# Kernel optimization log

Hardware: AMD Instinct MI355X
Metric: run time of the kernel (lower is better)

## Reference

```python
"""Hybrid bidirectional diffusion / flow-matching backbone: one inference step for two request groups that share weights.

Layer i uses token mixer (i mod 3): 0 = bidirectional chunked gated DeltaNet, 1 = multi-head latent attention
(low-rank KV, decoupled rotary key), 2 = grouped-query attention with QK-norm and 2-D axial rotary positions.
Every layer is followed by a squared-ReLU MLP. Each sub-layer is pre-RMSNorm + adaLN (shift, scale, gate from
SiLU(cond) @ w_mod + b_mod). Context tokens use the learned vector c_ctx as cond and read only context tokens;
latent tokens use c and read all context tokens plus all latent tokens. Context carries no position.

Inputs:
  x_prompt (BATCH, SEQ, D_MODEL)            context tokens of new requests (group i)
  x_sample (DEC_BATCH, DEC_SEQ, D_MODEL)    noisy latent tokens on a grid of width GRID_W (group ii)
  state_gdn_fwd, state_gdn_bwd (DEC_BATCH, N_LAYERS_A, H_A, DK_A, DV_A)   final context scan states per direction
  cache_mla_ckv   (DEC_BATCH, N_LAYERS_B, PAST_LEN, KV_LORA)               normalised compressed context KV
  cache_mla_krope (DEC_BATCH, N_LAYERS_B, PAST_LEN, ROPE_B)                shared decoupled context key (unrotated)
  cache_gqa_k, cache_gqa_v (DEC_BATCH, N_LAYERS_C, PAST_LEN, KVH_C, HD_C)  context keys (QK-normed) / values
  c (DEC_BATCH, D_MODEL), c_ctx (D_MODEL,), then the weights.
Returns the tuple
  (y_prompt (BATCH, SEQ, D_MODEL), y_sample (DEC_BATCH, DEC_SEQ, D_MODEL),
   state_gdn_fwd (BATCH, N_LAYERS_A, H_A, DK_A, DV_A), state_gdn_bwd (same),
   cache_mla_ckv (BATCH, N_LAYERS_B, SEQ, KV_LORA), cache_mla_krope (BATCH, N_LAYERS_B, SEQ, ROPE_B),
   cache_gqa_k (BATCH, N_LAYERS_C, SEQ, KVH_C, HD_C), cache_gqa_v (same)).
"""
import math
import jax
import jax.numpy as jnp
from jax import lax

D_MODEL = 1024
BATCH = 16
SEQ = 256
DEPTH = 4
DEC_BATCH = 8
DEC_SEQ = 2048
PAST_LEN = 512

GRID_W = 64
N_MIXERS = 3
N_LAYERS_A = (DEPTH + 2) // N_MIXERS
N_LAYERS_B = (DEPTH + 1) // N_MIXERS
N_LAYERS_C = DEPTH // N_MIXERS
D_FF = 4 * D_MODEL
N_MOD = 6
EPS = 1e-6
ROPE_THETA = 10000.0
Q_BLOCK = 128
H_A = 8
DK_A = 128
DV_A = 128
WK_A = H_A * DK_A
WV_A = H_A * DV_A
CONV_K = 3
CHUNK = 64
H_B = 8
Q_LORA = 384
KV_LORA = 256
NOPE_B = 128
ROPE_B = 64
V_B = 128
H_C = 8
KVH_C = 2
HD_C = 128


def rms_norm(x, g):
    xf = x.astype(jnp.float32)
    y = xf * lax.rsqrt(jnp.mean(xf * xf, axis=-1, keepdims=True) + EPS)
    return (y * g.astype(jnp.float32)).astype(x.dtype)


def l2_norm(x):
    xf = x.astype(jnp.float32)
    return (xf * lax.rsqrt(jnp.sum(xf * xf, axis=-1, keepdims=True) + EPS)).astype(x.dtype)


def adaln(cond, w_mod, b_mod):
    m = jax.nn.silu(cond) @ w_mod + b_mod
    return jnp.split(m[:, None, :], N_MOD, axis=-1)


def modulated_norm(x, g, shift, scale):
    return rms_norm(x, g) * (1 + scale) + shift


def sq_relu_mlp(h, w_in, w_out):
    return jnp.square(jax.nn.relu(h @ w_in)) @ w_out


def grid_positions(rows):
    row = jnp.repeat(jnp.arange(rows, dtype=jnp.float32), GRID_W)
    col = jnp.tile(jnp.arange(GRID_W, dtype=jnp.float32), rows)
    return row, col


def rope_1d(x, pos):
    half = x.shape[-1] // 2
    freqs = ROPE_THETA ** (-jnp.arange(half, dtype=jnp.float32) / half)
    ang = pos[:, None] * freqs[None, :]
    cos = jnp.cos(ang)[None, :, None, :]
    sin = jnp.sin(ang)[None, :, None, :]
    x1 = x[..., :half].astype(jnp.float32)
    x2 = x[..., half:].astype(jnp.float32)
    return jnp.concatenate([x1 * cos - x2 * sin, x1 * sin + x2 * cos], axis=-1).astype(x.dtype)


def axial_rope(x, row_pos, col_pos):
    half = x.shape[-1] // 2
    return jnp.concatenate([rope_1d(x[..., :half], row_pos), rope_1d(x[..., half:], col_pos)], axis=-1)


def block_attention(q, k, v):
    b, sq, h, dk = q.shape
    hk, dv = k.shape[2], v.shape[-1]
    grp = h // hk
    scale = dk ** -0.5
    qb = jnp.moveaxis(q.reshape(b, sq // Q_BLOCK, Q_BLOCK, hk, grp, dk), 1, 0)

    def one_block(q_blk):
        s = jnp.einsum('bqkgd,bskd->bkgqs', q_blk, k, preferred_element_type=jnp.float32) * scale
        p = jax.nn.softmax(s, axis=-1).astype(v.dtype)
        return jnp.einsum('bkgqs,bskd->bqkgd', p, v)

    o = lax.map(one_block, qb)
    return jnp.moveaxis(o, 0, 1).reshape(b, sq, h, dv)


def centred_depthwise_conv(x, w):
    pad = (CONV_K - 1) // 2
    return lax.conv_general_dilated(x, w[:, None, :].astype(x.dtype), window_strides=(1,),
                                    padding=[(pad, pad)], dimension_numbers=('NWC', 'WIO', 'NWC'),
                                    feature_group_count=x.shape[-1])


def gated_delta_chunked(q, k, v, g, beta, s0):
    '''Gated delta rule S_t = a_t (I - b_t k_t k_t^T) S_{t-1} + b_t k_t v_t^T, o_t = S_t^T q_t, in chunks.
    q, k (B, S, H, DK); v (B, S, H, DV); g = log a, beta (B, S, H); s0 (B, H, DK, DV).'''
    f32 = jnp.float32
    b, n_tok, h, _ = q.shape
    dv = v.shape[-1]
    n = n_tok // CHUNK

    def chunks(t):
        t = t.astype(f32).reshape((b, n, CHUNK, h) + t.shape[3:])
        return jnp.moveaxis(t, 3, 1)

    qc, kc, vc, gc, bc = map(chunks, (q, k, v, g, beta))
    gcum = jnp.cumsum(gc, axis=-1)
    idx = jnp.arange(CHUNK)
    incl = idx[:, None] >= idx[None, :]
    strict = idx[:, None] > idx[None, :]
    decay = jnp.exp(jnp.where(incl, gcum[..., :, None] - gcum[..., None, :], -jnp.inf))
    kb = kc * bc[..., None]
    a_mat = jnp.where(strict, jnp.einsum('bhncd,bhnmd->bhncm', kb, kc) * decay, 0.0)
    lower = a_mat + jnp.eye(CHUNK, dtype=f32)
    rhs = jnp.concatenate([vc * bc[..., None], kb * jnp.exp(gcum)[..., None]], axis=-1)
    sol = lax.linalg.triangular_solve(lower, rhs, left_side=True, lower=True, unit_diagonal=True)
    u, w = sol[..., :dv], sol[..., dv:]
    qk = jnp.einsum('bhncd,bhnmd->bhncm', qc, kc) * decay
    q_dec = qc * jnp.exp(gcum)[..., None]
    k_dec = kc * jnp.exp(gcum[..., -1:] - gcum)[..., None]
    g_tot = jnp.exp(gcum[..., -1])
    xs = tuple(jnp.moveaxis(t, 2, 0) for t in (u, w, qk, q_dec, k_dec, g_tot))

    def step(state, xs_i):
        u_i, w_i, qk_i, qd_i, kd_i, gt_i = xs_i
        v_new = u_i - jnp.einsum('bhcd,bhde->bhce', w_i, state)
        o_i = jnp.einsum('bhcd,bhde->bhce', qd_i, state) + jnp.einsum('bhcm,bhme->bhce', qk_i, v_new)
        state = state * gt_i[..., None, None] + jnp.einsum('bhcd,bhce->bhde', kd_i, v_new)
        return state, o_i

    s_fin, o = lax.scan(step, s0.astype(f32), xs)
    o = jnp.transpose(o, (1, 0, 3, 2, 4)).reshape(b, n_tok, h, dv)
    return o.astype(v.dtype), s_fin


def gdn_mixer(h, p, s0_fwd, s0_bwd):
    w_in, conv_w, a_log, dt_bias, out_norm, w_out = p
    b, s, _ = h.shape
    proj = h @ w_in
    n_qkv = 2 * WK_A + WV_A
    qkv = jax.nn.silu(centred_depthwise_conv(proj[..., :n_qkv], conv_w))
    z = proj[..., n_qkv:n_qkv + WV_A]
    gb = proj[..., n_qkv + WV_A:].astype(jnp.float32).reshape(b, s, 2, 2, H_A)
    q = l2_norm(qkv[..., :WK_A].reshape(b, s, H_A, DK_A)) * (DK_A ** -0.5)
    k = l2_norm(qkv[..., WK_A:2 * WK_A].reshape(b, s, H_A, DK_A))
    v = qkv[..., 2 * WK_A:].reshape(b, s, H_A, DV_A)
    g = -jnp.exp(a_log.astype(jnp.float32)) * jax.nn.softplus(gb[:, :, 0] + dt_bias.astype(jnp.float32))
    beta = jax.nn.sigmoid(gb[:, :, 1])
    o_f, s_f = gated_delta_chunked(q, k, v, g[:, :, 0], beta[:, :, 0], s0_fwd)
    rev = lambda t: jnp.flip(t, axis=1)
    o_b, s_b = gated_delta_chunked(rev(q), rev(k), rev(v), rev(g[:, :, 1]), rev(beta[:, :, 1]), s0_bwd)
    o = rms_norm(o_f + rev(o_b), out_norm) * jax.nn.silu(z).reshape(b, s, H_A, DV_A)
    return o.reshape(b, s, WV_A) @ w_out, s_f, s_b


def mla_project(h, p):
    w_down, q_lat_g, kv_lat_g, w_uq, w_ukv, qn_nope, qn_rope, kn_nope, kn_rope, w_out = p
    b, s, _ = h.shape
    proj = h @ w_down
    cq = rms_norm(proj[..., :Q_LORA], q_lat_g)
    ckv = rms_norm(proj[..., Q_LORA:Q_LORA + KV_LORA], kv_lat_g)
    k_rope = rms_norm(proj[..., Q_LORA + KV_LORA:], kn_rope)
    q = (cq @ w_uq).reshape(b, s, H_B, NOPE_B + ROPE_B)
    return rms_norm(q[..., :NOPE_B], qn_nope), rms_norm(q[..., NOPE_B:], qn_rope), ckv, k_rope


def mla_keys_values(ckv, k_rope, p):
    w_ukv, kn_nope = p[4], p[7]
    b, s, _ = ckv.shape
    kv = (ckv @ w_ukv).reshape(b, s, H_B, NOPE_B + V_B)
    k_nope = rms_norm(kv[..., :NOPE_B], kn_nope)
    k_rope_h = jnp.broadcast_to(k_rope[:, :, None, :], (b, s, H_B, ROPE_B))
    return jnp.concatenate([k_nope, k_rope_h], axis=-1), kv[..., NOPE_B:]


def mla_context(h, p):
    b, s, _ = h.shape
    q_nope, q_rope, ckv, k_rope = mla_project(h, p)
    k, v = mla_keys_values(ckv, k_rope, p)
    o = block_attention(jnp.concatenate([q_nope, q_rope], axis=-1), k, v)
    return o.reshape(b, s, H_B * V_B) @ p[9], ckv, k_rope


def mla_latent(h, ckv_ctx, krope_ctx, row_pos, col_pos, p):
    b, s, _ = h.shape
    q_nope, q_rope, ckv, k_rope = mla_project(h, p)
    q_rope = axial_rope(q_rope, row_pos, col_pos)
    k_rope = axial_rope(k_rope[:, :, None, :], row_pos, col_pos)[:, :, 0]
    k_lat, v_lat = mla_keys_values(ckv, k_rope, p)
    k_ctx, v_ctx = mla_keys_values(ckv_ctx, krope_ctx, p)
    o = block_attention(jnp.concatenate([q_nope, q_rope], axis=-1),
                        jnp.concatenate([k_ctx, k_lat], axis=1), jnp.concatenate([v_ctx, v_lat], axis=1))
    return o.reshape(b, s, H_B * V_B) @ p[9]


def gqa_project(h, p):
    w_in, q_g, k_g, _ = p
    b, s, _ = h.shape
    proj = h @ w_in
    q = rms_norm(proj[..., :H_C * HD_C].reshape(b, s, H_C, HD_C), q_g)
    k = rms_norm(proj[..., H_C * HD_C:(H_C + KVH_C) * HD_C].reshape(b, s, KVH_C, HD_C), k_g)
    v = proj[..., (H_C + KVH_C) * HD_C:].reshape(b, s, KVH_C, HD_C)
    return q, k, v


def gqa_context(h, p):
    b, s, _ = h.shape
    q, k, v = gqa_project(h, p)
    o = block_attention(q, k, v)
    return o.reshape(b, s, H_C * HD_C) @ p[3], k, v


def gqa_latent(h, k_ctx, v_ctx, row_pos, col_pos, p):
    b, s, _ = h.shape
    q, k, v = gqa_project(h, p)
    q = axial_rope(q, row_pos, col_pos)
    k = axial_rope(k, row_pos, col_pos)
    o = block_attention(q, jnp.concatenate([k_ctx, k], axis=1), jnp.concatenate([v_ctx, v], axis=1))
    return o.reshape(b, s, H_C * HD_C) @ p[3]


def setup_inputs(seed: int = 0) -> dict:
    key = jax.random.key(seed)
    keys = iter(jax.random.split(key, 64))
    f32 = jnp.float32
    d = D_MODEL

    def normal(shape, scale):
        return scale * jax.random.normal(next(keys), shape, f32)

    def gain(shape):
        return 1.0 + 0.05 * jax.random.normal(next(keys), shape, f32)

    a_log = jnp.log(jax.random.uniform(next(keys), (N_LAYERS_A, 2, H_A), f32, 1.0, 16.0))
    dt = jnp.exp(jax.random.uniform(next(keys), (N_LAYERS_A, 2, H_A), f32, math.log(1e-3), math.log(1e-1)))
    dt_bias = dt + jnp.log(-jnp.expm1(-dt))
    return {
        'x_prompt': normal((BATCH, SEQ, d), 1.0),
        'x_sample': normal((DEC_BATCH, DEC_SEQ, d), 1.0),
        'state_gdn_fwd': normal((DEC_BATCH, N_LAYERS_A, H_A, DK_A, DV_A), 0.2),
        'state_gdn_bwd': normal((DEC_BATCH, N_LAYERS_A, H_A, DK_A, DV_A), 0.2),
        'cache_mla_ckv': normal((DEC_BATCH, N_LAYERS_B, PAST_LEN, KV_LORA), 1.0),
        'cache_mla_krope': normal((DEC_BATCH, N_LAYERS_B, PAST_LEN, ROPE_B), 1.0),
        'cache_gqa_k': normal((DEC_BATCH, N_LAYERS_C, PAST_LEN, KVH_C, HD_C), 1.0),
        'cache_gqa_v': normal((DEC_BATCH, N_LAYERS_C, PAST_LEN, KVH_C, HD_C), 1.0),
        'c': normal((DEC_BATCH, d), 1.0),
        'c_ctx': normal((d,), 1.0),
        'norm_mix': gain((DEPTH, d)),
        'norm_mlp': gain((DEPTH, d)),
        'w_mod': normal((DEPTH, d, N_MOD * d), 0.5 * d ** -0.5),
        'b_mod': normal((DEPTH, N_MOD * d), 0.02),
        'w_mlp_in': normal((DEPTH, d, D_FF), d ** -0.5),
        'w_mlp_out': normal((DEPTH, D_FF, d), D_FF ** -0.5),
        'gdn_w_in': normal((N_LAYERS_A, d, 2 * WK_A + 2 * WV_A + 4 * H_A), d ** -0.5),
        'gdn_conv': normal((N_LAYERS_A, CONV_K, 2 * WK_A + WV_A), CONV_K ** -0.5),
        'gdn_a_log': a_log,
        'gdn_dt_bias': dt_bias,
        'gdn_out_norm': gain((N_LAYERS_A, DV_A)),
        'gdn_w_out': normal((N_LAYERS_A, WV_A, d), WV_A ** -0.5),
        'mla_w_down': normal((N_LAYERS_B, d, Q_LORA + KV_LORA + ROPE_B), d ** -0.5),
        'mla_q_lat_norm': gain((N_LAYERS_B, Q_LORA)),
        'mla_kv_lat_norm': gain((N_LAYERS_B, KV_LORA)),
        'mla_w_uq': normal((N_LAYERS_B, Q_LORA, H_B * (NOPE_B + ROPE_B)), Q_LORA ** -0.5),
        'mla_w_ukv': normal((N_LAYERS_B, KV_LORA, H_B * (NOPE_B + V_B)), KV_LORA ** -0.5),
        'mla_qn_nope': gain((N_LAYERS_B, NOPE_B)),
        'mla_qn_rope': gain((N_LAYERS_B, ROPE_B)),
        'mla_kn_nope': gain((N_LAYERS_B, NOPE_B)),
        'mla_kn_rope': gain((N_LAYERS_B, ROPE_B)),
        'mla_w_out': normal((N_LAYERS_B, H_B * V_B, d), (H_B * V_B) ** -0.5),
        'gqa_w_in': normal((N_LAYERS_C, d, (H_C + 2 * KVH_C) * HD_C), d ** -0.5),
        'gqa_q_norm': gain((N_LAYERS_C, HD_C)),
        'gqa_k_norm': gain((N_LAYERS_C, HD_C)),
        'gqa_w_out': normal((N_LAYERS_C, H_C * HD_C, d), (H_C * HD_C) ** -0.5),
    }


def reference(x_prompt, x_sample, state_gdn_fwd, state_gdn_bwd, cache_mla_ckv, cache_mla_krope, cache_gqa_k,
              cache_gqa_v, c, c_ctx, norm_mix, norm_mlp, w_mod, b_mod, w_mlp_in, w_mlp_out, gdn_w_in, gdn_conv,
              gdn_a_log, gdn_dt_bias, gdn_out_norm, gdn_w_out, mla_w_down, mla_q_lat_norm, mla_kv_lat_norm,
              mla_w_uq, mla_w_ukv, mla_qn_nope, mla_qn_rope, mla_kn_nope, mla_kn_rope, mla_w_out, gqa_w_in,
              gqa_q_norm, gqa_k_norm, gqa_w_out):
    rows = x_sample.shape[1] // GRID_W
    row_pos, col_pos = grid_positions(rows)
    xp, xs = x_prompt, x_sample
    bp = x_prompt.shape[0]
    cond_ctx = c_ctx[None, :]
    gdn_f, gdn_b, mla_c, mla_r, gqa_k, gqa_v = [], [], [], [], [], []
    for i in range(DEPTH):
        kind, j = i % N_MIXERS, i // N_MIXERS
        mp = adaln(cond_ctx, w_mod[i], b_mod[i])
        ms = adaln(c, w_mod[i], b_mod[i])
        hp = modulated_norm(xp, norm_mix[i], mp[0], mp[1])
        hs = modulated_norm(xs, norm_mix[i], ms[0], ms[1])
        if kind == 0:
            p = (gdn_w_in[j], gdn_conv[j], gdn_a_log[j], gdn_dt_bias[j], gdn_out_norm[j], gdn_w_out[j])
            zero = jnp.zeros((bp, H_A, DK_A, DV_A), jnp.float32)
            op, s_f, s_b = gdn_mixer(hp, p, zero, zero)
            os_, _, _ = gdn_mixer(hs, p, state_gdn_fwd[:, j], state_gdn_bwd[:, j])
            gdn_f.append(s_f)
            gdn_b.append(s_b)
        elif kind == 1:
            p = (mla_w_down[j], mla_q_lat_norm[j], mla_kv_lat_norm[j], mla_w_uq[j], mla_w_ukv[j],
                 mla_qn_nope[j], mla_qn_rope[j], mla_kn_nope[j], mla_kn_rope[j], mla_w_out[j])
            op, ckv, kr = mla_context(hp, p)
            os_ = mla_latent(hs, cache_mla_ckv[:, j], cache_mla_krope[:, j], row_pos, col_pos, p)
            mla_c.append(ckv)
            mla_r.append(kr)
        else:
            p = (gqa_w_in[j], gqa_q_norm[j], gqa_k_norm[j], gqa_w_out[j])
            op, kc, vc = gqa_context(hp, p)
            os_ = gqa_latent(hs, cache_gqa_k[:, j], cache_gqa_v[:, j], row_pos, col_pos, p)
            gqa_k.append(kc)
            gqa_v.append(vc)
        xp = xp + mp[2] * op
        xs = xs + ms[2] * os_
        hp = modulated_norm(xp, norm_mlp[i], mp[3], mp[4])
        hs = modulated_norm(xs, norm_mlp[i], ms[3], ms[4])
        xp = xp + mp[5] * sq_relu_mlp(hp, w_mlp_in[i], w_mlp_out[i])
        xs = xs + ms[5] * sq_relu_mlp(hs, w_mlp_in[i], w_mlp_out[i])
    dt = x_prompt.dtype
    new_gdn_fwd = jnp.stack(gdn_f, axis=1).astype(dt)
    new_gdn_bwd = jnp.stack(gdn_b, axis=1).astype(dt)
    new_mla_ckv = jnp.stack(mla_c, axis=1).astype(dt)
    new_mla_krope = jnp.stack(mla_r, axis=1).astype(dt)
    new_gqa_k = jnp.stack(gqa_k, axis=1).astype(dt)
    new_gqa_v = jnp.stack(gqa_v, axis=1).astype(dt)
    return (xp, xs, new_gdn_fwd, new_gdn_bwd, new_mla_ckv, new_mla_krope, new_gqa_k, new_gqa_v)
```

## Files before the change

### kernel.hip

```cpp
#include <hip/hip_runtime.h>
#include <hip/hip_cooperative_groups.h>
#include <cstdio>
namespace cg = cooperative_groups;

typedef unsigned short u16;
typedef __attribute__((ext_vector_type(8))) short bf16x8;
typedef __attribute__((ext_vector_type(4))) short bf16x4;
typedef __attribute__((ext_vector_type(4))) float f32x4;
typedef __attribute__((ext_vector_type(4))) unsigned u32x4;
typedef __attribute__((ext_vector_type(2))) unsigned u32x2;

#define DI __device__ __forceinline__

constexpr int NTOK = 20480;
constexpr int NPROMPT = 4096;
constexpr float EPS = 1e-6f;

constexpr size_t WS_MODS = 0;
constexpr size_t MODS_BYTES = 4ull * 9 * 6144 * 4;
constexpr size_t WS_BAR = 917504;
constexpr size_t WS_ROPE = 1048576;
constexpr size_t WS_WMIX = 1114112;
constexpr size_t WS_WMLP = 14090240;
constexpr size_t WS_HBUF = 30867456;
constexpr size_t WS_OBUF = 72810496;
constexpr size_t WS_R    = 114753536;
constexpr size_t R_ABUF = 0;
constexpr size_t R_PROJ = 0;
constexpr size_t R_VBUF = 167772160;
constexpr size_t R_TBUF = 209715200;
constexpr size_t R_GBUF = 251658240;
constexpr size_t R_GCB  = 254279680;
constexpr size_t R_BETA = 255590400;
constexpr size_t R_DPROJ = 0;
constexpr size_t R_Q    = 0;
constexpr size_t R_CQ   = 62914560;
constexpr size_t R_CKV  = 78643200;
constexpr size_t R_KM   = 91226112;
constexpr size_t R_VTM  = 166723584;
constexpr size_t R_KG   = 41943040;
constexpr size_t R_VTG  = 54525952;
constexpr size_t WM_IN = 0;
constexpr size_t WM_OUT = 4325376;
constexpr size_t WM_UQ = 5373952;
constexpr size_t WM_UKV = 5963776;
constexpr size_t O_SF = 20971520, O_SB = 25165824, O_CKV = 29360128, O_KR = 30408704, O_GK = 30670848, O_GV = 31719424;

struct P {
  const float* in[36];
  float* out;
  char* ws;
};

typedef __attribute__((ext_vector_type(2))) float f32x2_t;
typedef __attribute__((ext_vector_type(2))) __bf16 bf16x2_t;
DI u16 f2bf(float x) { return __builtin_bit_cast(u16, (__bf16)x); }
DI float bf2f(u16 h) { return __uint_as_float(((unsigned)h) << 16); }
DI unsigned pack2(float a, float b) { f32x2_t v; v[0] = a; v[1] = b; return __builtin_bit_cast(unsigned, __builtin_convertvector(v, bf16x2_t)); }
DI float bflo(unsigned w) { return __uint_as_float(w << 16); }
DI float bfhi(unsigned w) { return __uint_as_float(w & 0xffff0000u); }
DI f32x4 mma(bf16x8 a, bf16x8 b, f32x4 c) { return __builtin_amdgcn_mfma_f32_16x16x32_bf16(a, b, c, 0, 0, 0); }
DI bf16x8 pack8(f32x4 a, f32x4 b) {
  u32x4 p; p[0] = pack2(a[0], a[1]); p[1] = pack2(a[2], a[3]); p[2] = pack2(b[0], b[1]); p[3] = pack2(b[2], b[3]);
  return __builtin_bit_cast(bf16x8, p);
}
DI bf16x8 ld8(const u16* p) { return *(const bf16x8*)p; }
DI bf16x8 ld44(const u16* p0, const u16* p1) {
  u32x2 a = *(const u32x2*)p0; u32x2 b = *(const u32x2*)p1;
  u32x4 r; r[0] = a[0]; r[1] = a[1]; r[2] = b[0]; r[3] = b[1];
  return __builtin_bit_cast(bf16x8, r);
}
DI void st4bf(u16* p, float a, float b, float c, float d) { u32x2 v; v[0] = pack2(a, b); v[1] = pack2(c, d); *(u32x2*)p = v; }
DI float wave_sum(float v) {
  v += __shfl_xor(v, 1); v += __shfl_xor(v, 2); v += __shfl_xor(v, 4); v += __shfl_xor(v, 8); v += __shfl_xor(v, 16); v += __shfl_xor(v, 32);
  return v;
}
DI float sum_g(float v) { v += __shfl_xor(v, 16); v += __shfl_xor(v, 32); return v; }
DI int opaque_tid() { int t = threadIdx.x; asm volatile("" : "+v"(t)); return t; }
DI int opaque_bid() { int t = __builtin_amdgcn_readfirstlane((int)blockIdx.x); asm volatile("" : "+s"(t)); return t; }
DI char* opaque_ptr(char* q) {
  unsigned lo = __builtin_amdgcn_readfirstlane((unsigned)(size_t)q), hi = __builtin_amdgcn_readfirstlane((unsigned)((size_t)q >> 32));
  asm volatile("" : "+s"(lo), "+s"(hi));
  return (char*)(((size_t)hi << 32) | (size_t)lo);
}
DI int cond_of(int t) { return t < NPROMPT ? 0 : 1 + ((t - NPROMPT) >> 11); }
DI int kvrow_of_tok(int t) { return t < NPROMPT ? t : NPROMPT + ((t - NPROMPT) >> 11) * 2560 + 512 + ((t - NPROMPT) & 2047); }

template <int NI, class Epi>
DI void gemm_tile(const u16* __restrict__ A, int lda, const u16* __restrict__ Bt, int ldb, int K, int m0, int n0, u16* smem, Epi& epi) {
  constexpr int MI = 16 / NI;
  constexpr int WN = 8 / NI;
  const int tid = opaque_tid(), lane = tid & 63, wid = tid >> 6, l15 = lane & 15, g = lane >> 4;
  const int wm = wid / WN, wn = wid % WN;
  u16* sA = smem; u16* sB = smem + 128 * 64;
  f32x4 acc[MI][NI];
#pragma unroll
  for (int mi = 0; mi < MI; ++mi)
#pragma unroll
    for (int ni = 0; ni < NI; ++ni) { acc[mi][ni][0] = 0.f; acc[mi][ni][1] = 0.f; acc[mi][ni][2] = 0.f; acc[mi][ni][3] = 0.f; }
  const int lrow = tid >> 3, lkc = (tid & 7) * 8;
  const int wofs = lrow * 64 + (((tid & 7) ^ ((lrow >> 1) & 7)) * 8);
  const int rsw = (l15 >> 1) & 7;
  const int rofs0 = l15 * 64 + ((g ^ rsw) * 8), rofs1 = l15 * 64 + (((4 + g) ^ rsw) * 8);
  const u16* pa = A + (size_t)(m0 + lrow) * lda + lkc;
  const u16* pb = Bt + (size_t)(n0 + lrow) * ldb + lkc;
  u32x4 ra[2][4], rb[2][4];
  const int nk = K >> 6;
#pragma unroll
  for (int i = 0; i < 4; ++i) { ra[0][i] = *(const u32x4*)(pa + (size_t)i * 32 * lda); rb[0][i] = *(const u32x4*)(pb + (size_t)i * 32 * ldb); }
#pragma unroll
  for (int i = 0; i < 4; ++i) { ra[1][i] = *(const u32x4*)(pa + (size_t)i * 32 * lda + 64); rb[1][i] = *(const u32x4*)(pb + (size_t)i * 32 * ldb + 64); }
  for (int kt = 0; kt < nk; kt += 2) {
#pragma unroll
    for (int half = 0; half < 2; ++half) {
      __syncthreads();
#pragma unroll
      for (int i = 0; i < 4; ++i) { *(u32x4*)(sA + wofs + i * 32 * 64) = ra[half][i]; *(u32x4*)(sB + wofs + i * 32 * 64) = rb[half][i]; }
      __syncthreads();
      if (kt + half + 2 < nk) {
        const int ko = (kt + half + 2) * 64;
#pragma unroll
        for (int i = 0; i < 4; ++i) { ra[half][i] = *(const u32x4*)(pa + (size_t)i * 32 * lda + ko); rb[half][i] = *(const u32x4*)(pb + (size_t)i * 32 * ldb + ko); }
      }
#pragma unroll
      for (int ks = 0; ks < 2; ++ks) {
        const int ro = ks ? rofs1 : rofs0;
        bf16x8 af[MI], bfv[NI];
#pragma unroll
        for (int mi = 0; mi < MI; ++mi) af[mi] = ld8(sA + (wm * MI * 16 + mi * 16) * 64 + ro);
#pragma unroll
        for (int ni = 0; ni < NI; ++ni) bfv[ni] = ld8(sB + (wn * NI * 16 + ni * 16) * 64 + ro);
#pragma unroll
        for (int mi = 0; mi < MI; ++mi)
#pragma unroll
          for (int ni = 0; ni < NI; ++ni) acc[mi][ni] = mma(bfv[ni], af[mi], acc[mi][ni]);
      }
    }
  }
  epi.template run<MI, NI>(acc, m0 + wm * MI * 16, n0 + wn * NI * 16, l15, g);
}

struct EpiResid {
  const float* xin; float* xout; const float* gate;
  template <int MI, int NI> DI void run(f32x4 (&acc)[MI][NI], int mr, int nc, int l15, int g) {
#pragma unroll
    for (int mi = 0; mi < MI; ++mi)
#pragma unroll
      for (int ni = 0; ni < NI; ++ni) {
        const int m = mr + mi * 16 + l15, n = nc + ni * 16 + g * 4;
        const float4 xi = *(const float4*)(xin + (size_t)m * 1024 + n);
        const float4 gt = *(const float4*)(gate + n);
        float4 o; o.x = xi.x + gt.x * acc[mi][ni][0]; o.y = xi.y + gt.y * acc[mi][ni][1]; o.z = xi.z + gt.z * acc[mi][ni][2]; o.w = xi.w + gt.w * acc[mi][ni][3];
        *(float4*)(xout + (size_t)m * 1024 + n) = o;
      }
  }
};
struct EpiGdnIn {
  u16* proj; float* gbuf;
  template <int MI, int NI> DI void run(f32x4 (&acc)[MI][NI], int mr, int nc, int l15, int g) {
#pragma unroll
    for (int mi = 0; mi < MI; ++mi)
#pragma unroll
      for (int ni = 0; ni < NI; ++ni) {
        const int m = mr + mi * 16 + l15, n = nc + ni * 16 + g * 4;
        if (n < 4096) st4bf(proj + (size_t)m * 4096 + n, acc[mi][ni][0], acc[mi][ni][1], acc[mi][ni][2], acc[mi][ni][3]);
        else if (n < 4128) { float4 o; o.x = acc[mi][ni][0]; o.y = acc[mi][ni][1]; o.z = acc[mi][ni][2]; o.w = acc[mi][ni][3]; *(float4*)(gbuf + (size_t)m * 32 + (n - 4096)) = o; }
      }
  }
};
struct EpiMlpIn {
  u16* abuf;
  template <int MI, int NI> DI void run(f32x4 (&acc)[MI][NI], int mr, int nc, int l15, int g) {
#pragma unroll
    for (int mi = 0; mi < MI; ++mi)
#pragma unroll
      for (int ni = 0; ni < NI; ++ni) {
        const int m = mr + mi * 16 + l15, n = nc + ni * 16 + g * 4;
        float a = fmaxf(acc[mi][ni][0], 0.f), b = fmaxf(acc[mi][ni][1], 0.f), c = fmaxf(acc[mi][ni][2], 0.f), d = fmaxf(acc[mi][ni][3], 0.f);
        st4bf(abuf + (size_t)m * 4096 + n, a * a, b * b, c * c, d * d);
      }
  }
};
struct EpiF32 {
  float* dst; int ld;
  template <int MI, int NI> DI void run(f32x4 (&acc)[MI][NI], int mr, int nc, int l15, int g) {
#pragma unroll
    for (int mi = 0; mi < MI; ++mi)
#pragma unroll
      for (int ni = 0; ni < NI; ++ni) {
        const int m = mr + mi * 16 + l15, n = nc + ni * 16 + g * 4;
        float4 o; o.x = acc[mi][ni][0]; o.y = acc[mi][ni][1]; o.z = acc[mi][ni][2]; o.w = acc[mi][ni][3];
        *(float4*)(dst + (size_t)m * ld + n) = o;
      }
  }
};

DI void rope128(f32x4 (&v)[8], int rowp, int colp, int g, const float* cosT, const float* sinT) {
#pragma unroll
  for (int hf = 0; hf < 2; ++hf) {
    const int pos = hf ? colp : rowp;
#pragma unroll
    for (int a = 0; a < 2; ++a) {
      const int n1 = hf * 4 + a, n2 = n1 + 2;
      const float4 cs = *(const float4*)(cosT + pos * 32 + a * 16 + g * 4);
      const float4 sn = *(const float4*)(sinT + pos * 32 + a * 16 + g * 4);
      const float c4[4] = {cs.x, cs.y, cs.z, cs.w}, s4[4] = {sn.x, sn.y, sn.z, sn.w};
#pragma unroll
      for (int j = 0; j < 4; ++j) { const float x1 = v[n1][j], x2 = v[n2][j]; v[n1][j] = x1 * c4[j] - x2 * s4[j]; v[n2][j] = x1 * s4[j] + x2 * c4[j]; }
    }
  }
}
DI void rope64(f32x4* v, int rowp, int colp, int g, const float* cosT, const float* sinT) {
#pragma unroll
  for (int hf = 0; hf < 2; ++hf) {
    const int pos = hf ? colp : rowp;
    const int n1 = hf * 2, n2 = n1 + 1;
    const float4 cs = *(const float4*)(cosT + pos * 16 + g * 4);
    const float4 sn = *(const float4*)(sinT + pos * 16 + g * 4);
    const float c4[4] = {cs.x, cs.y, cs.z, cs.w}, s4[4] = {sn.x, sn.y, sn.z, sn.w};
#pragma unroll
    for (int j = 0; j < 4; ++j) { const float x1 = v[n1][j], x2 = v[n2][j]; v[n1][j] = x1 * c4[j] - x2 * s4[j]; v[n2][j] = x1 * s4[j] + x2 * c4[j]; }
  }
}

struct EpiGqaIn {
  u16* Q; u16* Kb; u16* Vt; const float* qg; const float* kg; const float* cosT; const float* sinT; float* out;
  template <int MI, int NI> DI void run(f32x4 (&acc)[MI][NI], int mr, int nc, int l15, int g) {
    const int nt = nc >> 7;
#pragma unroll
    for (int mi = 0; mi < MI; ++mi) {
      const int m = mr + mi * 16 + l15;
      const bool prompt = m < NPROMPT;
      const int s = prompt ? (m & 255) : ((m - NPROMPT) & 2047);
      const int rowp = s >> 6, colp = s & 63;
      const int kvrow = kvrow_of_tok(m);
      if (nt < 10) {
        float ss = 0.f;
#pragma unroll
        for (int ni = 0; ni < NI; ++ni)
#pragma unroll
          for (int j = 0; j < 4; ++j) ss += acc[mi][ni][j] * acc[mi][ni][j];
        ss = sum_g(ss);
        const float rs = rsqrtf(ss * (1.f / 128.f) + EPS);
        const float* gn = nt < 8 ? qg : kg;
#pragma unroll
        for (int ni = 0; ni < NI; ++ni) {
          const float4 gv = *(const float4*)(gn + ni * 16 + g * 4);
          acc[mi][ni][0] *= rs * gv.x; acc[mi][ni][1] *= rs * gv.y; acc[mi][ni][2] *= rs * gv.z; acc[mi][ni][3] *= rs * gv.w;
        }
        if (nt >= 8 && prompt) {
#pragma unroll
          for (int ni = 0; ni < NI; ++ni) { float4 o; o.x = acc[mi][ni][0]; o.y = acc[mi][ni][1]; o.z = acc[mi][ni][2]; o.w = acc[mi][ni][3]; *(float4*)(out + O_GK + (size_t)m * 256 + (nt - 8) * 128 + ni * 16 + g * 4) = o; }
        }
        if (!prompt) rope128(acc[mi], rowp, colp, g, cosT, sinT);
        u16* dst = nt < 8 ? Q + (size_t)m * 1024 + nt * 128 : Kb + (size_t)kvrow * 256 + (nt - 8) * 128;
#pragma unroll
        for (int ni = 0; ni < NI; ++ni) st4bf(dst + ni * 16 + g * 4, acc[mi][ni][0], acc[mi][ni][1], acc[mi][ni][2], acc[mi][ni][3]);
      } else {
        const int kvh = nt - 10;
        if (prompt) {
#pragma unroll
          for (int ni = 0; ni < NI; ++ni) { float4 o; o.x = acc[mi][ni][0]; o.y = acc[mi][ni][1]; o.z = acc[mi][ni][2]; o.w = acc[mi][ni][3]; *(float4*)(out + O_GV + (size_t)m * 256 + kvh * 128 + ni * 16 + g * 4) = o; }
        }
        size_t base; int kvlen, pos;
        if (prompt) { base = (size_t)(m >> 8) * 256 * 256; kvlen = 256; pos = m & 255; }
        else { const int b = (m - NPROMPT) >> 11; base = (size_t)(NPROMPT + b * 2560) * 256; kvlen = 2560; pos = 512 + s; }
#pragma unroll
        for (int ni = 0; ni < NI; ++ni)
#pragma unroll
          for (int j = 0; j < 4; ++j) Vt[base + (size_t)(kvh * 128 + ni * 16 + g * 4 + j) * kvlen + pos] = f2bf(acc[mi][ni][j]);
      }
    }
  }
};
struct EpiMlaUq {
  u16* Q; const float* gnope; const float* grope; const float* cosT; const float* sinT;
  template <int MI, int NI> DI void run(f32x4 (&acc)[MI][NI], int mr, int nc, int l15, int g) {
    const int nt = nc >> 7;
#pragma unroll
    for (int mi = 0; mi < MI; ++mi) {
      const int m = mr + mi * 16 + l15;
      const bool prompt = m < NPROMPT;
      const int s = prompt ? (m & 255) : ((m - NPROMPT) & 2047);
      const int rowp = s >> 6, colp = s & 63;
      if (nt < 8) {
        float ss = 0.f;
#pragma unroll
        for (int ni = 0; ni < NI; ++ni)
#pragma unroll
          for (int j = 0; j < 4; ++j) ss += acc[mi][ni][j] * acc[mi][ni][j];
        ss = sum_g(ss);
        const float rs = rsqrtf(ss * (1.f / 128.f) + EPS);
#pragma unroll
        for (int ni = 0; ni < NI; ++ni) {
          const float4 gv = *(const float4*)(gnope + ni * 16 + g * 4);
          st4bf(Q + (size_t)m * 1536 + nt * 192 + ni * 16 + g * 4, acc[mi][ni][0] * rs * gv.x, acc[mi][ni][1] * rs * gv.y, acc[mi][ni][2] * rs * gv.z, acc[mi][ni][3] * rs * gv.w);
        }
      } else {
#pragma unroll
        for (int hh = 0; hh < 2; ++hh) {
          const int h = (nt - 8) * 2 + hh;
          float ss = 0.f;
#pragma unroll
          for (int ni = 0; ni < 4; ++ni)
#pragma unroll
            for (int j = 0; j < 4; ++j) ss += acc[mi][hh * 4 + ni][j] * acc[mi][hh * 4 + ni][j];
          ss = sum_g(ss);
          const float rs = rsqrtf(ss * (1.f / 64.f) + EPS);
#pragma unroll
          for (int ni = 0; ni < 4; ++ni) {
            const float4 gv = *(const float4*)(grope + ni * 16 + g * 4);
            acc[mi][hh * 4 + ni][0] *= rs * gv.x; acc[mi][hh * 4 + ni][1] *= rs * gv.y; acc[mi][hh * 4 + ni][2] *= rs * gv.z; acc[mi][hh * 4 + ni][3] *= rs * gv.w;
          }
          if (!prompt) rope64(&acc[mi][hh * 4], rowp, colp, g, cosT, sinT);
#pragma unroll
          for (int ni = 0; ni < 4; ++ni)
            st4bf(Q + (size_t)m * 1536 + h * 192 + 128 + ni * 16 + g * 4, acc[mi][hh * 4 + ni][0], acc[mi][hh * 4 + ni][1], acc[mi][hh * 4 + ni][2], acc[mi][hh * 4 + ni][3]);
        }
      }
    }
  }
};
struct EpiMlaUkv {
  u16* Kb; u16* Vt; const float* gnope;
  template <int MI, int NI> DI void run(f32x4 (&acc)[MI][NI], int mr, int nc, int l15, int g) {
    const int nt = nc >> 7, h = nt >> 1;
#pragma unroll
    for (int mi = 0; mi < MI; ++mi) {
      const int m = mr + mi * 16 + l15;
      if ((nt & 1) == 0) {
        float ss = 0.f;
#pragma unroll
        for (int ni = 0; ni < NI; ++ni)
#pragma unroll
          for (int j = 0; j < 4; ++j) ss += acc[mi][ni][j] * acc[mi][ni][j];
        ss = sum_g(ss);
        const float rs = rsqrtf(ss * (1.f / 128.f) + EPS);
#pragma unroll
        for (int ni = 0; ni < NI; ++ni) {
          const float4 gv = *(const float4*)(gnope + ni * 16 + g * 4);
          st4bf(Kb + (size_t)m * 1536 + h * 192 + ni * 16 + g * 4, acc[mi][ni][0] * rs * gv.x, acc[mi][ni][1] * rs * gv.y, acc[mi][ni][2] * rs * gv.z, acc[mi][ni][3] * rs * gv.w);
        }
      } else {
        size_t base; int kvlen, pos;
        if (m < NPROMPT) { base = (size_t)(m >> 8) * 256 * 1024; kvlen = 256; pos = m & 255; }
        else { const int r = m - NPROMPT; const int b = r / 2560; base = (size_t)(NPROMPT + b * 2560) * 1024; kvlen = 2560; pos = r - b * 2560; }
#pragma unroll
        for (int ni = 0; ni < NI; ++ni)
#pragma unroll
          for (int j = 0; j < 4; ++j) Vt[base + (size_t)(h * 128 + ni * 16 + g * 4 + j) * kvlen + pos] = f2bf(acc[mi][ni][j]);
      }
    }
  }
};

DI void convert_tile(const float* __restrict__ W, int K, int N, u16* __restrict__ Bt, int tile, int perm, float* sT) {
  const int nkt = K >> 6;
  const int kt = tile % nkt, nt = tile / nkt;
  const int k0 = kt * 64, n0 = nt * 64;
  const int tid = opaque_tid();
  __syncthreads();
  {
    const int n = tid & 63, kq = tid >> 6;
    int nd = n0 + n, ns = nd;
    if (perm == 1) { if (nd < 1024) ns = (nd >> 7) * 192 + (nd & 127); else { const int x = nd - 1024; ns = (x >> 6) * 192 + 128 + (x & 63); } }
    const bool ok = nd < N;
#pragma unroll
    for (int r = 0; r < 16; ++r) { const int k = r * 4 + kq; sT[k * 65 + n] = ok ? W[(size_t)(k0 + k) * N + ns] : 0.f; }
  }
  __syncthreads();
  {
    const int n = tid >> 2, kq = (tid & 3) * 16;
    u32x4 a, b;
#pragma unroll
    for (int e = 0; e < 4; ++e) { a[e] = pack2(sT[(kq + 2 * e) * 65 + n], sT[(kq + 2 * e + 1) * 65 + n]); b[e] = pack2(sT[(kq + 8 + 2 * e) * 65 + n], sT[(kq + 9 + 2 * e) * 65 + n]); }
    u16* dst = Bt + (size_t)(n0 + n) * K + k0 + kq;
    *(u32x4*)dst = a; *(u32x4*)(dst + 8) = b;
  }
}

DI void norm_rows(const P& p, int layer, bool from_input, int item, const float* gnorm, int shift_idx, int scale_idx) {
  const int tidn = opaque_tid();
  char* const ws = opaque_ptr(p.ws);
  const int lane = tidn & 63, wid = tidn >> 6;
  const int t = item * 4 + wid;
  const float* x = from_input ? (t < NPROMPT ? p.in[0] + (size_t)t * 1024 : p.in[1] + (size_t)(t - NPROMPT) * 1024) : p.out + (size_t)t * 1024;
  const float* mods = (const float*)(ws + WS_MODS) + ((size_t)layer * 9 + cond_of(t)) * 6144;
  u16* h = (u16*)(ws + WS_HBUF) + (size_t)t * 1024;
  float4 v[4]; float ss = 0.f;
#pragma unroll
  for (int e = 0; e < 4; ++e) { v[e] = *(const float4*)(x + e * 256 + lane * 4); ss += v[e].x * v[e].x + v[e].y * v[e].y + v[e].z * v[e].z + v[e].w * v[e].w; }
  ss = wave_sum(ss);
  const float rs = rsqrtf(ss * (1.f / 1024.f) + EPS);
#pragma unroll
  for (int e = 0; e < 4; ++e) {
    const int c = e * 256 + lane * 4;
    const float4 gv = *(const float4*)(gnorm + c);
    const float4 sc = *(const float4*)(mods + scale_idx * 1024 + c);
    const float4 sh = *(const float4*)(mods + shift_idx * 1024 + c);
    st4bf(h + c, v[e].x * rs * gv.x * (1.f + sc.x) + sh.x, v[e].y * rs * gv.y * (1.f + sc.y) + sh.y, v[e].z * rs * gv.z * (1.f + sc.z) + sh.z, v[e].w * rs * gv.w * (1.f + sc.w) + sh.w);
  }
}

template <int DK, int HK>
DI void attn_phase(const u16* __restrict__ Q, const u16* __restrict__ Kb, const u16* __restrict__ Vt, u16* __restrict__ obuf, char* smem_raw) {
  const int bid = opaque_bid();
  constexpr int KS = DK / 32, KSTR = DK + 8, QSTR = 8 * DK, KROW = HK * DK, GRP = 8 / HK;
  constexpr int CPR = DK / 8;
  constexpr int KCH = 64 * CPR / 256;
  u16* sK = (u16*)smem_raw;
  u16* sV = sK + 64 * KSTR;
  const int tid = opaque_tid(), lane = tid & 63, wid = tid >> 6, l15 = lane & 15, g = lane >> 4;
  const float sc = rsqrtf((float)DK) * 1.4426950408889634f;
  for (int item = bid; item < 1280; item += gridDim.x) {
    int qb, h, kvlen, tokbase, kvbase;
    if (item < 1024) { const int b = item >> 7, rem = item & 127; h = rem & 7; qb = rem >> 3; kvlen = 2560; tokbase = NPROMPT + b * 2048; kvbase = NPROMPT + b * 2560; }
    else { const int it2 = item - 1024; const int b = it2 >> 4, rem = it2 & 15; h = rem & 7; qb = rem >> 3; kvlen = 256; tokbase = b * 256; kvbase = b * 256; }
    const int kvh = h / GRP;
    const u16* Kp = Kb + (size_t)kvbase * KROW + kvh * DK;
    const u16* Vp = Vt + (size_t)kvbase * (HK * 128) + (size_t)kvh * 128 * kvlen;
    const int qrow0 = tokbase + qb * 128 + wid * 32;
    bf16x8 qf[2][KS];
#pragma unroll
    for (int qi = 0; qi < 2; ++qi)
#pragma unroll
      for (int ks = 0; ks < KS; ++ks) qf[qi][ks] = ld8(Q + (size_t)(qrow0 + qi * 16 + l15) * QSTR + h * DK + ks * 32 + g * 8);
    f32x4 ot[2][8];
#pragma unroll
    for (int qi = 0; qi < 2; ++qi)
#pragma unroll
      for (int dj = 0; dj < 8; ++dj) { ot[qi][dj][0] = 0.f; ot[qi][dj][1] = 0.f; ot[qi][dj][2] = 0.f; ot[qi][dj][3] = 0.f; }
    float mrun[2] = {-1e30f, -1e30f}, lrun[2] = {0.f, 0.f};
    const int ntiles = kvlen >> 6;
    const unsigned toffK = (unsigned)((tid >> 3) * KROW + (tid & 7) * 8), toffV = (unsigned)((tid >> 3) * kvlen + (tid & 7) * 8);
    const int ldsoffK = (tid >> 3) * KSTR + (tid & 7) * 8, ldsoffV = (tid >> 3) * 72 + (tid & 7) * 8;
    u32x4 rk[KCH], rv[4];
#pragma unroll
    for (int i = 0; i < KCH; ++i) { const int rh = i & 1, cgp = i >> 1; rk[i] = *(const u32x4*)(Kp + (size_t)(rh * 32 * KROW + cgp * 64) + toffK); }
#pragma unroll
    for (int i = 0; i < 4; ++i) rv[i] = *(const u32x4*)(Vp + (size_t)i * 32 * kvlen + toffV);
    for (int kt = 0; kt < ntiles; ++kt) {
      const u16* Kt = Kp + (size_t)(kt + 1) * 64 * KROW;
      const u16* Vtp = Vp + (kt + 1) * 64;
      const bool more = kt + 1 < ntiles;
      __syncthreads();
#pragma unroll
      for (int i = 0; i < KCH; ++i) { const int rh = i & 1, cgp = i >> 1; *(u32x4*)(sK + ldsoffK + rh * 32 * KSTR + cgp * 64) = rk[i]; }
#pragma unroll
      for (int i = 0; i < 4; ++i) *(u32x4*)(sV + ldsoffV + i * 32 * 72) = rv[i];
      __syncthreads();
      if (more) {
#pragma unroll
        for (int i = 0; i < KCH; ++i) { const int rh = i & 1, cgp = i >> 1; rk[i] = *(const u32x4*)(Kt + (size_t)(rh * 32 * KROW + cgp * 64) + toffK); }
      }
      __builtin_amdgcn_sched_barrier(0);
      f32x4 st[2][4];
#pragma unroll
      for (int qi = 0; qi < 2; ++qi)
#pragma unroll
        for (int kj = 0; kj < 4; ++kj) { st[qi][kj][0] = 0.f; st[qi][kj][1] = 0.f; st[qi][kj][2] = 0.f; st[qi][kj][3] = 0.f; }
#pragma unroll
      for (int ks = 0; ks < KS; ++ks) {
#pragma unroll
        for (int kj = 0; kj < 4; ++kj) {
          const bf16x8 ka = ld8(sK + (kj * 16 + l15) * KSTR + ks * 32 + g * 8);
          st[0][kj] = mma(ka, qf[0][ks], st[0][kj]);
          st[1][kj] = mma(ka, qf[1][ks], st[1][kj]);
        }
        __builtin_amdgcn_sched_barrier(0);
      }
      bf16x8 pf[2][2];
#pragma unroll
      for (int qi = 0; qi < 2; ++qi) {
        float mx = -1e30f;
#pragma unroll
        for (int kj = 0; kj < 4; ++kj)
#pragma unroll
          for (int r = 0; r < 4; ++r) mx = fmaxf(mx, st[qi][kj][r]);
        mx = fmaxf(mx, __shfl_xor(mx, 16)); mx = fmaxf(mx, __shfl_xor(mx, 32));
        const float mnew = fmaxf(mrun[qi], mx);
        const float alpha = __builtin_amdgcn_exp2f((mrun[qi] - mnew) * sc);
        mrun[qi] = mnew;
        float ps = 0.f;
#pragma unroll
        for (int kj = 0; kj < 4; ++kj)
#pragma unroll
          for (int r = 0; r < 4; ++r) { const float pv = __builtin_amdgcn_exp2f((st[qi][kj][r] - mnew) * sc); st[qi][kj][r] = pv; ps += pv; }
        lrun[qi] = lrun[qi] * alpha + ps;
#pragma unroll
        for (int dj = 0; dj < 8; ++dj) { ot[qi][dj][0] *= alpha; ot[qi][dj][1] *= alpha; ot[qi][dj][2] *= alpha; ot[qi][dj][3] *= alpha; }
        pf[qi][0] = pack8(st[qi][0], st[qi][1]);
        pf[qi][1] = pack8(st[qi][2], st[qi][3]);
        __builtin_amdgcn_sched_barrier(0);
      }
      if (more) {
#pragma unroll
        for (int i = 0; i < 4; ++i) rv[i] = *(const u32x4*)(Vtp + (size_t)i * 32 * kvlen + toffV);
      }
      __builtin_amdgcn_sched_barrier(0);
#pragma unroll
      for (int kk = 0; kk < 2; ++kk)
#pragma unroll
        for (int dj = 0; dj < 8; ++dj) {
          const u16* vp = sV + (dj * 16 + l15) * 72 + kk * 32 + g * 4;
          const bf16x8 va = ld44(vp, vp + 16);
          ot[0][dj] = mma(va, pf[0][kk], ot[0][dj]);
          ot[1][dj] = mma(va, pf[1][kk], ot[1][dj]);
          if ((dj & 3) == 3) __builtin_amdgcn_sched_barrier(0);
        }
    }
#pragma unroll
    for (int qi = 0; qi < 2; ++qi) {
      const float inv = 1.f / sum_g(lrun[qi]);
      u16* dst = obuf + (size_t)(qrow0 + qi * 16 + l15) * 1024 + h * 128 + g * 4;
#pragma unroll
      for (int dj = 0; dj < 8; ++dj) st4bf(dst + dj * 16, ot[qi][dj][0] * inv, ot[qi][dj][1] * inv, ot[qi][dj][2] * inv, ot[qi][dj][3] * inv);
    }
  }
}

DI void gdn_chunk_phase(const P& p, int j, char* smem_raw) {
  const int bid = opaque_bid();
  char* const ws = opaque_ptr(p.ws);
  u16* sK = (u16*)smem_raw;
  float* sA = (float*)(smem_raw + 17408);
  float* sG = (float*)(smem_raw + 17408 + 32768);
  float* sBt = sG + 128;
  const int tid = opaque_tid(), lane = tid & 63, wid = tid >> 6, l15 = lane & 15, g = lane >> 4;
  const u16* proj = (const u16*)(ws + WS_R + R_PROJ);
  u16* qn = (u16*)(ws + WS_HBUF); u16* kn = (u16*)(ws + WS_OBUF); u16* vb = (u16*)(ws + WS_R + R_VBUF);
  u16* Tbuf = (u16*)(ws + WS_R + R_TBUF);
  const float* gbuf = (const float*)(ws + WS_R + R_GBUF);
  float* gcb = (float*)(ws + WS_R + R_GCB); float* betab = (float*)(ws + WS_R + R_BETA);
  const float* conv = p.in[17] + (size_t)j * 3 * 3072;
  const float* a_log = p.in[18] + j * 16; const float* dt_bias = p.in[19] + j * 16;
  for (int unit = bid; unit < 2560; unit += gridDim.x) {
    const int cgi = unit >> 3, h = unit & 7;
    int c, nch; if (cgi < 64) { c = cgi & 3; nch = 4; } else { c = (cgi - 64) & 31; nch = 32; }
    const int t0 = cgi * 64;
    const bool has_prev = c > 0, has_next = c < nch - 1;
    __syncthreads();
    {
      const int r = tid >> 4, cc = (tid & 15) * 8;
#pragma unroll
      for (int part = 0; part < 3; ++part) {
        const int ch = part * 1024 + h * 128 + cc;
        float w0[8], w1[8], w2[8];
#pragma unroll
        for (int e = 0; e < 8; ++e) { w0[e] = conv[ch + e]; w1[e] = conv[3072 + ch + e]; w2[e] = conv[6144 + ch + e]; }
        u16* dstb = part == 0 ? qn : (part == 1 ? kn : vb);
        for (int it = 0; it < 4; ++it) {
          const int i = it * 16 + r, t = t0 + i;
          const u16* src = proj + (size_t)t * 4096 + ch;
          const u32x4 xc = *(const u32x4*)src;
          u32x4 xp = {0u, 0u, 0u, 0u}, xn = {0u, 0u, 0u, 0u};
          if (i > 0 || has_prev) xp = *(const u32x4*)(src - 4096);
          if (i < 63 || has_next) xn = *(const u32x4*)(src + 4096);
          float y[8];
#pragma unroll
          for (int e = 0; e < 4; ++e) {
            float a = w0[2 * e] * bflo(xp[e]) + w1[2 * e] * bflo(xc[e]) + w2[2 * e] * bflo(xn[e]);
            float b = w0[2 * e + 1] * bfhi(xp[e]) + w1[2 * e + 1] * bfhi(xc[e]) + w2[2 * e + 1] * bfhi(xn[e]);
            y[2 * e] = a / (1.f + __expf(-a)); y[2 * e + 1] = b / (1.f + __expf(-b));
          }
          if (part < 2) {
            float ss = 0.f;
#pragma unroll
            for (int e = 0; e < 8; ++e) ss += y[e] * y[e];
            ss += __shfl_xor(ss, 1); ss += __shfl_xor(ss, 2); ss += __shfl_xor(ss, 4); ss += __shfl_xor(ss, 8);
            const float rs = rsqrtf(ss + EPS) * (part == 0 ? 0.08838834764831845f : 1.f);
#pragma unroll
            for (int e = 0; e < 8; ++e) y[e] *= rs;
          }
          u32x4 o; o[0] = pack2(y[0], y[1]); o[1] = pack2(y[2], y[3]); o[2] = pack2(y[4], y[5]); o[3] = pack2(y[6], y[7]);
          *(u32x4*)(dstb + (size_t)t * 1024 + h * 128 + cc) = o;
          if (part == 1) *(u32x4*)(sK + i * 136 + cc) = o;
        }
      }
    }
    if (tid < 128) {
      const int dir = tid >> 6, L = tid & 63;
      const int i = dir ? 63 - L : L;
      const float* gb = gbuf + (size_t)(t0 + i) * 32;
      const float gin = gb[dir * 8 + h], bin = gb[16 + dir * 8 + h];
      const float x = gin + dt_bias[dir * 8 + h];
      const float sp = fmaxf(x, 0.f) + log1pf(expf(-fabsf(x)));
      float gv = -expf(a_log[dir * 8 + h]) * sp;
      const float bt = 1.f / (1.f + expf(-bin));
#pragma unroll
      for (int off = 1; off < 64; off <<= 1) { const float v = __shfl_up(gv, off); if (L >= off) gv += v; }
      sG[dir * 64 + i] = gv; sBt[dir * 64 + i] = bt;
      gcb[((size_t)(t0 + i) * 8 + h) * 2 + dir] = gv; betab[((size_t)(t0 + i) * 8 + h) * 2 + dir] = bt;
    }
    __syncthreads();
    {
      f32x4 ga[4];
#pragma unroll
      for (int mt = 0; mt < 4; ++mt) { ga[mt][0] = 0.f; ga[mt][1] = 0.f; ga[mt][2] = 0.f; ga[mt][3] = 0.f; }
#pragma unroll
      for (int ks = 0; ks < 4; ++ks) {
        const bf16x8 a = ld8(sK + (wid * 16 + l15) * 136 + ks * 32 + g * 8);
#pragma unroll
        for (int mt = 0; mt < 4; ++mt) { const bf16x8 b = ld8(sK + (mt * 16 + l15) * 136 + ks * 32 + g * 8); ga[mt] = mma(a, b, ga[mt]); }
      }
#pragma unroll
      for (int dir = 0; dir < 2; ++dir)
#pragma unroll
        for (int mt = 0; mt < 4; ++mt)
#pragma unroll
          for (int r = 0; r < 4; ++r) {
            const int i = wid * 16 + g * 4 + r, m = mt * 16 + l15;
            const bool valid = dir ? (i < m) : (i > m);
            const float val = valid ? sBt[dir * 64 + i] * ga[mt][r] * __expf(sG[dir * 64 + i] - sG[dir * 64 + m]) : 0.f;
            const int ii = dir ? 63 - i : i, mm = dir ? 63 - m : m;
            sA[dir * 4096 + ii * 64 + mm] = val;
          }
    }
    __syncthreads();
    if (wid < 2) {
      const int dir = wid;
      float* Am = sA + dir * 4096;
      for (int i = 0; i < 64; ++i) {
        float a = (i == lane) ? 1.f : 0.f;
        int m = 0;
        for (; m + 8 <= i; m += 8) {
          const float4 a0 = *(const float4*)(Am + i * 64 + m), a1 = *(const float4*)(Am + i * 64 + m + 4);
          float tv[8];
#pragma unroll
          for (int e = 0; e < 8; ++e) tv[e] = Am[(m + e) * 64 + lane];
          a -= a0.x * tv[0]; a -= a0.y * tv[1]; a -= a0.z * tv[2]; a -= a0.w * tv[3];
          a -= a1.x * tv[4]; a -= a1.y * tv[5]; a -= a1.z * tv[6]; a -= a1.w * tv[7];
        }
        for (; m < i; ++m) a -= Am[i * 64 + m] * Am[m * 64 + lane];
        Am[i * 64 + lane] = a;
      }
      const int mn = dir ? 63 - lane : lane;
      const float bm = sBt[dir * 64 + mn];
      u16* Td = Tbuf + ((size_t)unit * 2 + dir) * 4096;
#pragma unroll 4
      for (int i = 0; i < 64; ++i) { const int in_ = dir ? 63 - i : i; Td[in_ * 64 + mn] = f2bf(Am[i * 64 + lane] * bm); }
    }
  }
}

DI void gdn_scan_phase(const P& p, int j, char* smem_raw) {
  const int bid = opaque_bid();
  char* const ws = opaque_ptr(p.ws);
  u16* sK = (u16*)smem_raw;
  u16* sKT = sK + 64 * 136;
  u16* sVT = sKT + 128 * 72;
  u16* sST = sVT + 32 * 72;
  u16* sVN = sST + 32 * 136;
  u16* sVD = sVN + 32 * 72;
  float* sGc = (float*)(sVD + 32 * 72);
  const int tid = opaque_tid(), lane = tid & 63, w = tid >> 6, l15 = lane & 15, g = lane >> 4;
  const u16* qn = (const u16*)(ws + WS_HBUF); const u16* kn = (const u16*)(ws + WS_OBUF); const u16* vb = (const u16*)(ws + WS_R + R_VBUF);
  const u16* Tbuf = (const u16*)(ws + WS_R + R_TBUF);
  const float* gcb = (const float*)(ws + WS_R + R_GCB);
  u16* obase = (u16*)(ws + WS_R + R_PROJ);
  for (int wk = bid; wk < 1536; wk += gridDim.x) {
    int seq, rem;
    if (wk < 512) { seq = 16 + (wk >> 6); rem = wk & 63; } else { seq = (wk - 512) >> 6; rem = (wk - 512) & 63; }
    const int h = rem >> 3, dir = (rem >> 2) & 1, dvq = rem & 3;
    const int nch = seq < 16 ? 4 : 32;
    const int cgb = seq < 16 ? seq * 4 : 64 + (seq - 16) * 32;
    f32x4 S[2][2];
    if (seq >= 16) {
      const float* s0 = p.in[2 + dir] + (((size_t)(seq - 16) * 2 + j) * 8 + h) * 16384;
#pragma unroll
      for (int dt = 0; dt < 2; ++dt)
#pragma unroll
        for (int et = 0; et < 2; ++et)
#pragma unroll
          for (int r = 0; r < 4; ++r) S[dt][et][r] = s0[(size_t)(w * 32 + dt * 16 + g * 4 + r) * 128 + dvq * 32 + et * 16 + l15];
    } else {
#pragma unroll
      for (int dt = 0; dt < 2; ++dt)
#pragma unroll
        for (int et = 0; et < 2; ++et) { S[dt][et][0] = 0.f; S[dt][et][1] = 0.f; S[dt][et][2] = 0.f; S[dt][et][3] = 0.f; }
    }
    __syncthreads();
#pragma unroll
    for (int dt = 0; dt < 2; ++dt)
#pragma unroll
      for (int et = 0; et < 2; ++et) st4bf(sST + (et * 16 + l15) * 136 + w * 32 + dt * 16 + g * 4, S[dt][et][0], S[dt][et][1], S[dt][et][2], S[dt][et][3]);
    u32x4 pk[4], pv; bf16x8 pq[4], pt[2]; float pg = 0.f;
#define SCAN_PREFETCH(cc) do { \
      const int t0n_ = (cgb + (cc)) * 64; const int unitn_ = (cgb + (cc)) * 8 + h; \
      _Pragma("unroll") for (int i = 0; i < 4; ++i) { const int row = tid & 63, dc = ((tid >> 6) + 4 * i) * 8; pk[i] = *(const u32x4*)(kn + (size_t)(t0n_ + row) * 1024 + h * 128 + dc); } \
      { const int row = tid & 63, ec = (tid >> 6) * 8; pv = *(const u32x4*)(vb + (size_t)(t0n_ + row) * 1024 + h * 128 + dvq * 32 + ec); } \
      if (tid < 64) pg = gcb[((size_t)(t0n_ + tid) * 8 + h) * 2 + dir]; \
      _Pragma("unroll") for (int ks = 0; ks < 4; ++ks) pq[ks] = ld8(qn + (size_t)(t0n_ + w * 16 + l15) * 1024 + h * 128 + ks * 32 + g * 8); \
      _Pragma("unroll") for (int ks = 0; ks < 2; ++ks) pt[ks] = ld8(Tbuf + ((size_t)unitn_ * 2 + dir) * 4096 + (w * 16 + l15) * 64 + ks * 32 + g * 8); \
    } while (0)
    SCAN_PREFETCH(dir ? nch - 1 : 0);
    for (int step = 0; step < nch; ++step) {
      const int c = dir ? nch - 1 - step : step;
      const int t0 = (cgb + c) * 64;
      const int unit = (cgb + c) * 8 + h;
#pragma unroll
      for (int i = 0; i < 4; ++i) {
        const int row = tid & 63, dc = ((tid >> 6) + 4 * i) * 8;
        const u32x4 v = pk[i];
        *(u32x4*)(sK + row * 136 + dc) = v;
#pragma unroll
        for (int e = 0; e < 4; ++e) { sKT[(dc + 2 * e) * 72 + row] = (u16)(v[e] & 0xffffu); sKT[(dc + 2 * e + 1) * 72 + row] = (u16)(v[e] >> 16); }
      }
      {
        const int row = tid & 63, ec = (tid >> 6) * 8;
        const u32x4 v = pv;
#pragma unroll
        for (int e = 0; e < 4; ++e) { sVT[(ec + 2 * e) * 72 + row] = (u16)(v[e] & 0xffffu); sVT[(ec + 2 * e + 1) * 72 + row] = (u16)(v[e] >> 16); }
      }
      if (tid < 64) sGc[tid] = pg;
      bf16x8 qf[4], tf[2];
#pragma unroll
      for (int ks = 0; ks < 4; ++ks) qf[ks] = pq[ks];
#pragma unroll
      for (int ks = 0; ks < 2; ++ks) tf[ks] = pt[ks];
      __syncthreads();
      if (step + 1 < nch) { const int cn = dir ? nch - 2 - step : step + 1; SCAN_PREFETCH(cn); }
      const float gl = dir ? sGc[0] : sGc[63];
      f32x4 ua[2];
#pragma unroll
      for (int et = 0; et < 2; ++et) {
        ua[et][0] = 0.f; ua[et][1] = 0.f; ua[et][2] = 0.f; ua[et][3] = 0.f;
#pragma unroll
        for (int ks = 0; ks < 2; ++ks) ua[et] = mma(tf[ks], ld8(sVT + (et * 16 + l15) * 72 + ks * 32 + g * 8), ua[et]);
      }
      bf16x8 tf2[2];
#pragma unroll
      for (int ks = 0; ks < 2; ++ks) {
        const u32x4 tw = __builtin_bit_cast(u32x4, tf[ks]);
        u32x4 o;
#pragma unroll
        for (int e = 0; e < 4; ++e) {
          const int m = ks * 32 + g * 8 + 2 * e;
          o[e] = pack2(bflo(tw[e]) * __expf(sGc[m]), bfhi(tw[e]) * __expf(sGc[m + 1]));
        }
        tf2[ks] = __builtin_bit_cast(bf16x8, o);
      }
      bf16x8 wf[4];
#pragma unroll
      for (int kq = 0; kq < 4; ++kq) {
        f32x4 wa[2];
#pragma unroll
        for (int hh = 0; hh < 2; ++hh) {
          const int dt = kq * 2 + hh;
          wa[hh][0] = 0.f; wa[hh][1] = 0.f; wa[hh][2] = 0.f; wa[hh][3] = 0.f;
#pragma unroll
          for (int ks = 0; ks < 2; ++ks) wa[hh] = mma(ld8(sKT + (dt * 16 + l15) * 72 + ks * 32 + g * 8), tf2[ks], wa[hh]);
        }
        wf[kq] = pack8(wa[0], wa[1]);
      }
      f32x4 vn[2];
#pragma unroll
      for (int et = 0; et < 2; ++et) {
        f32x4 a; a[0] = 0.f; a[1] = 0.f; a[2] = 0.f; a[3] = 0.f;
#pragma unroll
        for (int kq = 0; kq < 4; ++kq) { const u16* sp = sST + (et * 16 + l15) * 136 + kq * 32 + g * 4; a = mma(wf[kq], ld44(sp, sp + 16), a); }
        vn[et][0] = ua[et][0] - a[0]; vn[et][1] = ua[et][1] - a[1]; vn[et][2] = ua[et][2] - a[2]; vn[et][3] = ua[et][3] - a[3];
      }
      bf16x8 qkf[2];
      {
        const int iq = w * 16 + l15;
        const float gi = sGc[iq];
#pragma unroll
        for (int kk = 0; kk < 2; ++kk) {
          f32x4 ka[2];
#pragma unroll
          for (int hh = 0; hh < 2; ++hh) {
            const int mt = kk * 2 + hh;
            ka[hh][0] = 0.f; ka[hh][1] = 0.f; ka[hh][2] = 0.f; ka[hh][3] = 0.f;
#pragma unroll
            for (int ks = 0; ks < 4; ++ks) ka[hh] = mma(ld8(sK + (mt * 16 + l15) * 136 + ks * 32 + g * 8), qf[ks], ka[hh]);
#pragma unroll
            for (int r = 0; r < 4; ++r) {
              const int m = mt * 16 + g * 4 + r;
              const bool valid = dir ? (iq <= m) : (iq >= m);
              ka[hh][r] = valid ? ka[hh][r] * __expf(gi - sGc[m]) : 0.f;
            }
          }
          qkf[kk] = pack8(ka[0], ka[1]);
        }
      }
#pragma unroll
      for (int et = 0; et < 2; ++et) {
        const int i0 = w * 16 + g * 4;
        st4bf(sVN + (et * 16 + l15) * 72 + i0, vn[et][0], vn[et][1], vn[et][2], vn[et][3]);
        st4bf(sVD + (et * 16 + l15) * 72 + i0, vn[et][0] * __expf(gl - sGc[i0]), vn[et][1] * __expf(gl - sGc[i0 + 1]), vn[et][2] * __expf(gl - sGc[i0 + 2]), vn[et][3] * __expf(gl - sGc[i0 + 3]));
      }
      __syncthreads();
#pragma unroll
      for (int et = 0; et < 2; ++et) {
        f32x4 a1; a1[0] = 0.f; a1[1] = 0.f; a1[2] = 0.f; a1[3] = 0.f;
#pragma unroll
        for (int ks = 0; ks < 4; ++ks) a1 = mma(qf[ks], ld8(sST + (et * 16 + l15) * 136 + ks * 32 + g * 8), a1);
        f32x4 a2; a2[0] = 0.f; a2[1] = 0.f; a2[2] = 0.f; a2[3] = 0.f;
#pragma unroll
        for (int kk = 0; kk < 2; ++kk) { const u16* sp = sVN + (et * 16 + l15) * 72 + kk * 32 + g * 4; a2 = mma(qkf[kk], ld44(sp, sp + 16), a2); }
#pragma unroll
        for (int r = 0; r < 4; ++r) {
          const int i = w * 16 + g * 4 + r;
          const float o = a1[r] * __expf(sGc[i]) + a2[r];
          obase[(size_t)(t0 + i) * 4096 + dir * 1024 + h * 128 + dvq * 32 + et * 16 + l15] = f2bf(o);
        }
      }
      {
        const float eg = __expf(gl);
#pragma unroll
        for (int dt = 0; dt < 2; ++dt)
#pragma unroll
          for (int et = 0; et < 2; ++et) {
            f32x4 a; a[0] = S[dt][et][0] * eg; a[1] = S[dt][et][1] * eg; a[2] = S[dt][et][2] * eg; a[3] = S[dt][et][3] * eg;
#pragma unroll
            for (int kk = 0; kk < 2; ++kk) a = mma(ld8(sKT + (w * 32 + dt * 16 + l15) * 72 + kk * 32 + g * 8), ld8(sVD + (et * 16 + l15) * 72 + kk * 32 + g * 8), a);
            S[dt][et] = a;
          }
      }
      __syncthreads();
#pragma unroll
      for (int dt = 0; dt < 2; ++dt)
#pragma unroll
        for (int et = 0; et < 2; ++et) st4bf(sST + (et * 16 + l15) * 136 + w * 32 + dt * 16 + g * 4, S[dt][et][0], S[dt][et][1], S[dt][et][2], S[dt][et][3]);
    }
    if (seq < 16) {
      float* so = p.out + (dir ? O_SB : O_SF) + (((size_t)seq * 2 + j) * 8 + h) * 16384;
#pragma unroll
      for (int dt = 0; dt < 2; ++dt)
#pragma unroll
        for (int et = 0; et < 2; ++et)
#pragma unroll
          for (int r = 0; r < 4; ++r) so[(size_t)(w * 32 + dt * 16 + g * 4 + r) * 128 + dvq * 32 + et * 16 + l15] = S[dt][et][r];
    }
  }
}

#define XB_TMO      128
#define XB_XCNT(j)  (256  + 64 * (j))
#define XB_XSUB(j)  (1280 + 64 * (j))
#define XB_XGEN(j)  (2304 + 64 * (j))
#define XB_TOP      3328
#define XB_TOPGEN   3392
#define XCD_BAR_WORDS 3456
#define XB_SPIN_CAP (1u << 20)
#define LAS __attribute__((address_space(3)))
DI unsigned xb_ld(unsigned* p)              { return __hip_atomic_load(p, __ATOMIC_RELAXED, __HIP_MEMORY_SCOPE_AGENT); }
DI unsigned xb_add(unsigned* p, unsigned v) { return __hip_atomic_fetch_add(p, v, __ATOMIC_RELAXED, __HIP_MEMORY_SCOPE_AGENT); }
DI unsigned xb_xcc_id() { return (unsigned)__builtin_amdgcn_s_getreg((3 << 11) | 20) & 0xFu; }
#define XB_SPIN(cond, bar) do { unsigned _sp = 0; while (cond) { __builtin_amdgcn_s_sleep(1); \
    if ((++_sp & 255u) == 0u) { if (xb_ld(&(bar)[XB_TMO])) break; if (_sp > XB_SPIN_CAP) { atomicAdd(&(bar)[XB_TMO], 1u); break; } } } } while (0)
struct XcdBarrier { unsigned* bar; unsigned x; volatile LAS unsigned* st; };
DI XcdBarrier xcd_barrier_post(unsigned* bar, volatile LAS unsigned* st) {
  XcdBarrier b; b.bar = bar; b.x = xb_xcc_id(); b.st = st;
  if (threadIdx.x == 0) (void)xb_add(&bar[XB_XCNT(b.x)], 1u);
  return b;
}
DI void xcd_barrier_complete(unsigned* bar, unsigned x, unsigned& nloc, unsigned& nx) {
  const unsigned Gn = gridDim.x * gridDim.y * gridDim.z;
  unsigned sum, cnt, mine, sp = 0u;
  for (;;) {
    sum = 0u; cnt = 0u; mine = 0u;
#pragma unroll
    for (unsigned j = 0; j < 16; ++j) { const unsigned c = xb_ld(&bar[XB_XCNT(j)]); sum += c; cnt += (c > 0u) ? 1u : 0u; mine = (j == x) ? c : mine; }
    if (sum == Gn) break;
    __builtin_amdgcn_s_sleep(1);
    if ((++sp & 255u) == 0u) { if (xb_ld(&bar[XB_TMO])) break; if (sp > XB_SPIN_CAP) { atomicAdd(&bar[XB_TMO], 1u); break; } }
  }
  nloc = mine > 0u ? mine : 1u; nx = cnt > 0u ? cnt : 1u;
}
DI void xcd_barrier(const XcdBarrier& b) {
  asm volatile("s_waitcnt vmcnt(0)" ::: "memory");
  __syncthreads();
  if (threadIdx.x == 0) {
    unsigned* bar = b.bar;
    __builtin_amdgcn_s_waitcnt(0);
    unsigned nloc = b.st[0], nx = b.st[1];
    if (nloc == 0u) { xcd_barrier_complete(bar, b.x, nloc, nx); b.st[0] = nloc; b.st[1] = nx; }
    const unsigned old = xb_add(&bar[XB_XSUB(b.x)], 1u);
    const unsigned gen = old / nloc;
    if (old + 1u == (gen + 1u) * nloc) {
      __builtin_amdgcn_fence(__ATOMIC_RELEASE, "agent");
      asm volatile("s_waitcnt vmcnt(0)" ::: "memory");
      const unsigned og = xb_add(&bar[XB_TOP], 1u);
      const unsigned tg = og / nx;
      if (og + 1u == (tg + 1u) * nx) xb_add(&bar[XB_TOPGEN], 1u);
      else XB_SPIN(xb_ld(&bar[XB_TOPGEN]) == tg, bar);
      __builtin_amdgcn_fence(__ATOMIC_ACQUIRE, "agent");
      xb_add(&bar[XB_XGEN(b.x)], 1u);
      asm volatile("s_waitcnt vmcnt(0)" ::: "memory");
    } else {
      XB_SPIN(xb_ld(&bar[XB_XGEN(b.x)]) == gen, bar);
      __builtin_amdgcn_fence(__ATOMIC_ACQUIRE, "agent");
      asm volatile("s_waitcnt vmcnt(0)" ::: "memory");
    }
  }
  __syncthreads();
}

__global__ void __launch_bounds__(256, 2) fwd_megakernel(P p) {
  cg::grid_group grid = cg::this_grid();
  __shared__ __attribute__((aligned(16))) char smem[60416];
  const int tid = opaque_tid(), lane = tid & 63, wid = tid >> 6;
  const int G = gridDim.x;
  __shared__ uint4 xb_words;
  if (threadIdx.x == 0) xb_words = make_uint4(0u, 0u, 0u, 0u);
  __syncthreads();
  (void)xcd_barrier_post((unsigned*)(p.ws + WS_BAR), (volatile LAS unsigned*)&xb_words);
#define GSYNC() do { XcdBarrier xb_; xb_.bar = (unsigned*)(opaque_ptr(p.ws) + WS_BAR); xb_.x = xb_xcc_id(); xb_.st = (volatile LAS unsigned*)&xb_words; xcd_barrier(xb_); } while (0)
  const int bid0 = opaque_bid();
  {
  char* const ws0 = opaque_ptr(p.ws);
  float* mods = (float*)(ws0 + WS_MODS);
  float* ropeT = (float*)(ws0 + WS_ROPE);
  float* cosG = ropeT, *sinG = ropeT + 2048, *cosM = ropeT + 4096, *sinM = ropeT + 5120;

  {
    float* sc = (float*)smem;
    float* red = sc + 9 * 128;
    float* part = (float*)(ws0 + WS_R);
    for (int item = bid0; item < 3072; item += G) {
      const int ks = item & 7, cgp = (item >> 3) % 96, layer = item / 768;
      __syncthreads();
      for (int e = tid; e < 9 * 128; e += 256) {
        const int ci = e >> 7, k = ks * 128 + (e & 127);
        const float v = ci == 0 ? p.in[9][k] : p.in[8][(ci - 1) * 1024 + k];
        sc[e] = v / (1.f + expf(-v));
      }
      __syncthreads();
      const int col = tid & 63, kg = tid >> 6;
      const float* wp = p.in[12] + ((size_t)layer * 1024 + ks * 128 + kg * 32) * 6144 + cgp * 64 + col;
      float acc[9];
#pragma unroll
      for (int ci = 0; ci < 9; ++ci) acc[ci] = 0.f;
#pragma unroll 8
      for (int kk = 0; kk < 32; ++kk) {
        const float wv = wp[(size_t)kk * 6144];
#pragma unroll
        for (int ci = 0; ci < 9; ++ci) acc[ci] += sc[ci * 128 + kg * 32 + kk] * wv;
      }
#pragma unroll
      for (int ci = 0; ci < 9; ++ci) red[(kg * 64 + col) * 9 + ci] = acc[ci];
      __syncthreads();
      if (kg == 0) {
        const int n = cgp * 64 + col;
        const float bias = ks == 0 ? p.in[13][(size_t)layer * 6144 + n] : 0.f;
#pragma unroll
        for (int ci = 0; ci < 9; ++ci) {
          const float s = red[col * 9 + ci] + red[(64 + col) * 9 + ci] + red[(128 + col) * 9 + ci] + red[(192 + col) * 9 + ci] + bias;
          part[(size_t)ks * 221184 + ((size_t)layer * 9 + ci) * 6144 + n] = s;
        }
      }
    }
    if (bid0 == G - 1) {
      for (int e = tid; e < 2048; e += 256) { const int pos = e >> 5, f = e & 31; const float fr = powf(10000.f, -(float)f / 32.f); const float a = (float)pos * fr; cosG[e] = cosf(a); sinG[e] = sinf(a); }
      for (int e = tid; e < 1024; e += 256) { const int pos = e >> 4, f = e & 15; const float fr = powf(10000.f, -(float)f / 16.f); const float a = (float)pos * fr; cosM[e] = cosf(a); sinM[e] = sinf(a); }
    }
  }
  grid.sync();
  {
    const float* part = (const float*)(ws0 + WS_R);
    for (int e = bid0 * 256 + tid; e < 221184; e += G * 256) {
      float sacc = 0.f;
#pragma unroll
      for (int ks = 0; ks < 8; ++ks) sacc += part[(size_t)ks * 221184 + e];
      mods[e] = sacc;
    }
  }
  }
  GSYNC();

#pragma unroll 1
  for (int layer = 0; layer < 4; ++layer) {
    const int kind = layer % 3, j = layer / 3;
    const int bid = opaque_bid();
    char* const ws = opaque_ptr(p.ws);
    float* mods = (float*)(ws + WS_MODS);
    float* ropeT = (float*)(ws + WS_ROPE);
    float* cosG = ropeT, *sinG = ropeT + 2048, *cosM = ropeT + 4096, *sinM = ropeT + 5120;
    u16* hbuf = (u16*)(ws + WS_HBUF);
    u16* obuf = (u16*)(ws + WS_OBUF);
    u16* wmix = (u16*)(ws + WS_WMIX);
    u16* wmlp = (u16*)(ws + WS_WMLP);
    char* R = ws + WS_R;
    const float* lmods = mods + (size_t)layer * 9 * 6144;
    {
      for (int it = bid; it < 5120; it += G) norm_rows(p, layer, layer == 0, it, p.in[10] + layer * 1024, 0, 1);
      float* sT = (float*)smem;
      for (int it = bid; it < 2048; it += G) {
        if (it < 1024) convert_tile(p.in[14] + (size_t)layer * 1024 * 4096, 1024, 4096, wmlp, it, 0, sT);
        else convert_tile(p.in[15] + (size_t)layer * 4096 * 1024, 4096, 1024, wmlp + 4194304, it - 1024, 0, sT);
      }
      if (kind == 0) {
        for (int it = bid; it < 1056 + 256; it += G) {
          if (it < 1056) convert_tile(p.in[16] + (size_t)j * 1024 * 4128, 1024, 4128, wmix + WM_IN, it, 0, sT);
          else convert_tile(p.in[21] + (size_t)j * 1024 * 1024, 1024, 1024, wmix + WM_OUT, it - 1056, 0, sT);
        }
      } else if (kind == 1) {
        for (int it = bid; it < 192 + 144 + 128 + 256; it += G) {
          if (it < 192) convert_tile(p.in[22], 1024, 704, wmix + WM_IN, it, 0, sT);
          else if (it < 336) convert_tile(p.in[25], 384, 1536, wmix + WM_UQ, it - 192, 1, sT);
          else if (it < 464) convert_tile(p.in[26], 256, 2048, wmix + WM_UKV, it - 336, 0, sT);
          else convert_tile(p.in[31], 1024, 1024, wmix + WM_OUT, it - 464, 0, sT);
        }
      } else {
        for (int it = bid; it < 384 + 256; it += G) {
          if (it < 384) convert_tile(p.in[32], 1024, 1536, wmix + WM_IN, it, 0, sT);
          else convert_tile(p.in[35], 1024, 1024, wmix + WM_OUT, it - 384, 0, sT);
        }
        u16* Kg = (u16*)(R + R_KG); u16* Vg = (u16*)(R + R_VTG);
        const int tid = opaque_tid();
        for (int it = bid; it < 512; it += G) {
          const int b = it >> 6, s0 = (it & 63) * 8;
          const int ch = tid;
          float kv[8], vv[8];
#pragma unroll
          for (int e = 0; e < 8; ++e) { kv[e] = p.in[6][((size_t)b * 512 + s0 + e) * 256 + ch]; vv[e] = p.in[7][((size_t)b * 512 + s0 + e) * 256 + ch]; }
#pragma unroll
          for (int e = 0; e < 8; ++e) Kg[(size_t)(NPROMPT + b * 2560 + s0 + e) * 256 + ch] = f2bf(kv[e]);
          u32x4 o; o[0] = pack2(vv[0], vv[1]); o[1] = pack2(vv[2], vv[3]); o[2] = pack2(vv[4], vv[5]); o[3] = pack2(vv[6], vv[7]);
          *(u32x4*)(Vg + (size_t)(NPROMPT + b * 2560) * 256 + (size_t)ch * 2560 + s0) = o;
        }
      }
    }
    GSYNC();

    if (kind == 0) {
      {
        EpiGdnIn epi; epi.proj = (u16*)(R + R_PROJ); epi.gbuf = (float*)(R + R_GBUF);
        for (int it = bid; it < 160 * 33; it += G) { const int mt = it / 33, nt = it % 33; gemm_tile<4>(hbuf, 1024, wmix + WM_IN, 1024, 1024, mt * 128, nt * 128, (u16*)smem, epi); }
      }
      GSYNC();
      gdn_chunk_phase(p, j, smem);
      GSYNC();
      gdn_scan_phase(p, j, smem);
      GSYNC();
      {
        const u16* pr = (const u16*)(R + R_PROJ);
        const float* on = p.in[20] + j * 128;
        const int tid = opaque_tid();
        for (int t = bid; t < NTOK; t += G) {
          const int h = tid >> 5, c = (tid & 31) * 4;
          const u16* row = pr + (size_t)t * 4096;
          const u32x2 f = *(const u32x2*)(row + h * 128 + c), b = *(const u32x2*)(row + 1024 + h * 128 + c), z = *(const u32x2*)(row + 3072 + h * 128 + c);
          float o[4] = {bflo(f[0]) + bflo(b[0]), bfhi(f[0]) + bfhi(b[0]), bflo(f[1]) + bflo(b[1]), bfhi(f[1]) + bfhi(b[1])};
          float zz[4] = {bflo(z[0]), bfhi(z[0]), bflo(z[1]), bfhi(z[1])};
          float ss = o[0] * o[0] + o[1] * o[1] + o[2] * o[2] + o[3] * o[3];
          ss += __shfl_xor(ss, 1); ss += __shfl_xor(ss, 2); ss += __shfl_xor(ss, 4); ss += __shfl_xor(ss, 8); ss += __shfl_xor(ss, 16);
          const float rs = rsqrtf(ss * (1.f / 128.f) + EPS);
          const float4 gn = *(const float4*)(on + c);
          const float gg[4] = {gn.x, gn.y, gn.z, gn.w};
          float y[4];
#pragma unroll
          for (int e = 0; e < 4; ++e) y[e] = o[e] * rs * gg[e] * (zz[e] / (1.f + __expf(-zz[e])));
          st4bf(obuf + (size_t)t * 1024 + h * 128 + c, y[0], y[1], y[2], y[3]);
        }
      }
      GSYNC();
    } else if (kind == 1) {
      {
        EpiF32 epi; epi.dst = (float*)(R + R_DPROJ); epi.ld = 768;
        for (int it = bid; it < 160 * 6; it += G) { const int mt = it / 6, nt = it % 6; gemm_tile<4>(hbuf, 1024, wmix + WM_IN, 1024, 1024, mt * 128, nt * 128, (u16*)smem, epi); }
      }
      GSYNC();
      {
        const float* dproj = (const float*)(R + R_DPROJ);
        u16* cq = (u16*)(R + R_CQ); u16* ckv = (u16*)(R + R_CKV); u16* Km = (u16*)(R + R_KM);
        const int tid = opaque_tid(), lane = tid & 63, wid = tid >> 6;
        for (int it = bid; it < 6144; it += G) {
          const int row = it * 4 + wid;
          if (row < NTOK) {
            const int t = row;
            const float* pr = dproj + (size_t)t * 768;
            float v[6]; float ss = 0.f;
#pragma unroll
            for (int e = 0; e < 6; ++e) { v[e] = pr[lane + 64 * e]; ss += v[e] * v[e]; }
            ss = wave_sum(ss);
            float rs = rsqrtf(ss * (1.f / 384.f) + EPS);
#pragma unroll
            for (int e = 0; e < 6; ++e) cq[(size_t)t * 384 + lane + 64 * e] = f2bf(v[e] * rs * p.in[23][lane + 64 * e]);
            const int kvrow = kvrow_of_tok(t);
            float wv[4]; ss = 0.f;
#pragma unroll
            for (int e = 0; e < 4; ++e) { wv[e] = pr[384 + lane + 64 * e]; ss += wv[e] * wv[e]; }
            ss = wave_sum(ss);
            rs = rsqrtf(ss * (1.f / 256.f) + EPS);
#pragma unroll
            for (int e = 0; e < 4; ++e) {
              const float o = wv[e] * rs * p.in[24][lane + 64 * e];
              ckv[(size_t)kvrow * 256 + lane + 64 * e] = f2bf(o);
              if (t < NPROMPT) p.out[O_CKV + (size_t)t * 256 + lane + 64 * e] = o;
            }
            const float x = pr[640 + lane];
            ss = wave_sum(x * x);
            float kr = x * rsqrtf(ss * (1.f / 64.f) + EPS) * p.in[30][lane];
            if (t < NPROMPT) p.out[O_KR + (size_t)t * 64 + lane] = kr;
            else {
              const int s = (t - NPROMPT) & 2047;
              const int pos = lane < 32 ? (s >> 6) : (s & 63);
              const float cs = cosM[pos * 16 + (lane & 15)], sn = sinM[pos * 16 + (lane & 15)];
              const float partner = __shfl_xor(kr, 16);
              kr = ((lane & 16) == 0) ? kr * cs - partner * sn : partner * sn + kr * cs;
            }
            const u16 kb = f2bf(kr);
#pragma unroll
            for (int hh = 0; hh < 8; ++hh) Km[(size_t)kvrow * 1536 + hh * 192 + 128 + lane] = kb;
          } else {
            const int r = row - NTOK; const int b = r >> 9, s = r & 511;
            const int kvrow = NPROMPT + b * 2560 + s;
#pragma unroll
            for (int e = 0; e < 4; ++e) ckv[(size_t)kvrow * 256 + lane + 64 * e] = f2bf(p.in[4][((size_t)b * 512 + s) * 256 + lane + 64 * e]);
            const u16 kb = f2bf(p.in[5][((size_t)b * 512 + s) * 64 + lane]);
#pragma unroll
            for (int hh = 0; hh < 8; ++hh) Km[(size_t)kvrow * 1536 + hh * 192 + 128 + lane] = kb;
          }
        }
      }
      GSYNC();
      {
        EpiMlaUq e1; e1.Q = (u16*)(R + R_Q); e1.gnope = p.in[27]; e1.grope = p.in[28]; e1.cosT = cosM; e1.sinT = sinM;
        for (int it = bid; it < 160 * 12; it += G) { const int mt = it / 12, nt = it % 12; gemm_tile<8>((const u16*)(R + R_CQ), 384, wmix + WM_UQ, 384, 384, mt * 128, nt * 128, (u16*)smem, e1); }
        EpiMlaUkv e2; e2.Kb = (u16*)(R + R_KM); e2.Vt = (u16*)(R + R_VTM); e2.gnope = p.in[29];
        for (int it = bid; it < 192 * 16; it += G) { const int mt = it / 16, nt = it % 16; gemm_tile<8>((const u16*)(R + R_CKV), 256, wmix + WM_UKV, 256, 256, mt * 128, nt * 128, (u16*)smem, e2); }
      }
      GSYNC();
      attn_phase<192, 8>((const u16*)(R + R_Q), (const u16*)(R + R_KM), (const u16*)(R + R_VTM), obuf, smem);
      GSYNC();
    } else {
      {
        EpiGqaIn epi; epi.Q = (u16*)(R + R_Q); epi.Kb = (u16*)(R + R_KG); epi.Vt = (u16*)(R + R_VTG); epi.qg = p.in[33]; epi.kg = p.in[34]; epi.cosT = cosG; epi.sinT = sinG; epi.out = p.out;
        for (int it = bid; it < 160 * 12; it += G) { const int mt = it / 12, nt = it % 12; gemm_tile<8>(hbuf, 1024, wmix + WM_IN, 1024, 1024, mt * 128, nt * 128, (u16*)smem, epi); }
      }
      GSYNC();
      attn_phase<128, 2>((const u16*)(R + R_Q), (const u16*)(R + R_KG), (const u16*)(R + R_VTG), obuf, smem);
      GSYNC();
    }

    for (int it = bid; it < 160 * 8; it += G) {
      const int mt = it >> 3, nt = it & 7; const int m0 = mt * 128;
      EpiResid epi;
      epi.xin = (layer == 0) ? (m0 < NPROMPT ? p.in[0] : p.in[1] - (size_t)NPROMPT * 1024) : p.out;
      epi.xout = p.out; epi.gate = lmods + (size_t)cond_of(m0) * 6144 + 2 * 1024;
      gemm_tile<4>(obuf, 1024, wmix + WM_OUT, 1024, 1024, m0, nt * 128, (u16*)smem, epi);
    }
    GSYNC();
    for (int it = bid; it < 5120; it += G) norm_rows(p, layer, false, it, p.in[11] + layer * 1024, 3, 4);
    GSYNC();
    {
      EpiMlpIn epi; epi.abuf = (u16*)(R + R_ABUF);
      for (int it = bid; it < 160 * 32; it += G) { const int mt = it >> 5, nt = it & 31; gemm_tile<4>(hbuf, 1024, wmlp, 1024, 1024, mt * 128, nt * 128, (u16*)smem, epi); }
    }
    GSYNC();
    for (int it = bid; it < 160 * 8; it += G) {
      const int mt = it >> 3, nt = it & 7; const int m0 = mt * 128;
      EpiResid epi; epi.xin = p.out; epi.xout = p.out; epi.gate = lmods + (size_t)cond_of(m0) * 6144 + 5 * 1024;
      gemm_tile<4>((const u16*)(R + R_ABUF), 4096, wmlp + 4194304, 4096, 4096, m0, nt * 128, (u16*)smem, epi);
    }
    GSYNC();
  }
}

extern "C" void kernel_launch(void* const* d_in, const int* in_sizes, int n_in, void* d_out, int out_size, void* d_ws, size_t ws_size, hipStream_t stream) {
  static int grid_blocks = 0;
  if (!grid_blocks) {
    int dev = 0, cus = 0, per_cu = 0;
    hipGetDevice(&dev);
    hipDeviceGetAttribute(&cus, hipDeviceAttributeMultiprocessorCount, dev);
    hipOccupancyMaxActiveBlocksPerMultiprocessor(&per_cu, fwd_megakernel, 256, 0);
    if (per_cu < 1) per_cu = 1;
    if (per_cu > 2) per_cu = 2;
    grid_blocks = cus * per_cu;
  }
  P p{};
  for (int i = 0; i < 36; ++i) p.in[i] = (const float*)d_in[i];
  p.out = (float*)d_out;
  p.ws = (char*)d_ws;
  (void)hipMemsetAsync((char*)d_ws + WS_BAR, 0, XCD_BAR_WORDS * 4, stream);
  void* args[] = {&p};
  hipError_t e = hipLaunchCooperativeKernel((void*)fwd_megakernel, dim3(grid_blocks), dim3(256), args, 0, stream);
  if (e != hipSuccess) fprintf(stderr, "cooperative launch failed: %s (grid %d)\n", hipGetErrorString(e), grid_blocks);
}
```

Baseline: 5.945 ms.

## Swizzle attention LDS tiles, mark pointers global, fuse softmax scale, replace grid sync

The attention K/V shared-memory tiles drop their padding and use an XOR swizzle with a permuted K row order, so V can be read with single 16-byte loads instead of paired 8-byte loads. All input, output and workspace pointers are cast to the global address space so the compiler can emit global rather than flat memory instructions. The softmax exponent is rewritten as one fma per element. The initial cooperative grid.sync is replaced by the custom XCD barrier, with the original call kept behind a condition that never holds. These changes aim to cut LDS bank conflicts, address-space overhead and sync cost, at the risk of wrong swizzle indexing.

```diff
diff --git a/kernel.hip b/kernel.hip
--- a/kernel.hip
+++ b/kernel.hip
@@ -81,8 +81,12 @@
 DI char* opaque_ptr(char* q) {
   unsigned lo = __builtin_amdgcn_readfirstlane((unsigned)(size_t)q), hi = __builtin_amdgcn_readfirstlane((unsigned)((size_t)q >> 32));
   asm volatile("" : "+s"(lo), "+s"(hi));
-  return (char*)(((size_t)hi << 32) | (size_t)lo);
-}
+  typedef __attribute__((address_space(1))) char gchar_t;
+  return (char*)(gchar_t*)(((size_t)hi << 32) | (size_t)lo);
+}
+template <class T> DI T* as_global(T* q) { typedef __attribute__((address_space(1))) T gT; return (T*)(gT*)q; }
+#define GIN(i) as_global(p.in[i])
+#define GOUT as_global(p.out)
 DI int cond_of(int t) { return t < NPROMPT ? 0 : 1 + ((t - NPROMPT) >> 11); }
 DI int kvrow_of_tok(int t) { return t < NPROMPT ? t : NPROMPT + ((t - NPROMPT) >> 11) * 2560 + 512 + ((t - NPROMPT) & 2047); }
 
@@ -381,10 +385,10 @@
 
 DI void norm_rows(const P& p, int layer, bool from_input, int item, const float* gnorm, int shift_idx, int scale_idx) {
   const int tidn = opaque_tid();
-  char* const ws = opaque_ptr(p.ws);
+  char* const ws = opaque_ptr(as_global(p.ws));
   const int lane = tidn & 63, wid = tidn >> 6;
   const int t = item * 4 + wid;
-  const float* x = from_input ? (t < NPROMPT ? p.in[0] + (size_t)t * 1024 : p.in[1] + (size_t)(t - NPROMPT) * 1024) : p.out + (size_t)t * 1024;
+  const float* x = from_input ? (t < NPROMPT ? GIN(0) + (size_t)t * 1024 : GIN(1) + (size_t)(t - NPROMPT) * 1024) : GOUT + (size_t)t * 1024;
   const float* mods = (const float*)(ws + WS_MODS) + ((size_t)layer * 9 + cond_of(t)) * 6144;
   u16* h = (u16*)(ws + WS_HBUF) + (size_t)t * 1024;
   float4 v[4]; float ss = 0.f;
@@ -405,7 +409,7 @@
 template <int DK, int HK>
 DI void attn_phase(const u16* __restrict__ Q, const u16* __restrict__ Kb, const u16* __restrict__ Vt, u16* __restrict__ obuf, char* smem_raw) {
   const int bid = opaque_bid();
-  constexpr int KS = DK / 32, KSTR = DK + 8, QSTR = 8 * DK, KROW = HK * DK, GRP = 8 / HK;
+  constexpr int KS = DK / 32, KSTR = DK, QSTR = 8 * DK, KROW = HK * DK, GRP = 8 / HK;
   constexpr int CPR = DK / 8;
   constexpr int KCH = 64 * CPR / 256;
   u16* sK = (u16*)smem_raw;
@@ -433,7 +437,11 @@
     float mrun[2] = {-1e30f, -1e30f}, lrun[2] = {0.f, 0.f};
     const int ntiles = kvlen >> 6;
     const unsigned toffK = (unsigned)((tid >> 3) * KROW + (tid & 7) * 8), toffV = (unsigned)((tid >> 3) * kvlen + (tid & 7) * 8);
-    const int ldsoffK = (tid >> 3) * KSTR + (tid & 7) * 8, ldsoffV = (tid >> 3) * 72 + (tid & 7) * 8;
+    const int kx = tid >> 3;
+    const int kperm = ((kx >> 2) & 1) * 16 + (kx >> 3) * 4 + (kx & 3);
+    const int kswz = (CPR == 16) ? (kperm & 15) : ((kperm >> 1) & 7);
+    const int ldsoffK = kperm * KSTR;
+    const int ldsoffV = (tid >> 3) * 64 + (((tid & 7) ^ (((tid >> 3) >> 1) & 7)) * 8);
     u32x4 rk[KCH], rv[4];
 #pragma unroll
     for (int i = 0; i < KCH; ++i) { const int rh = i & 1, cgp = i >> 1; rk[i] = *(const u32x4*)(Kp + (size_t)(rh * 32 * KROW + cgp * 64) + toffK); }
@@ -445,9 +453,9 @@
       const bool more = kt + 1 < ntiles;
       __syncthreads();
 #pragma unroll
-      for (int i = 0; i < KCH; ++i) { const int rh = i & 1, cgp = i >> 1; *(u32x4*)(sK + ldsoffK + rh * 32 * KSTR + cgp * 64) = rk[i]; }
-#pragma unroll
-      for (int i = 0; i < 4; ++i) *(u32x4*)(sV + ldsoffV + i * 32 * 72) = rv[i];
+      for (int i = 0; i < KCH; ++i) { const int rh = i & 1, cgp = i >> 1; const int c = (tid & 7) + 8 * cgp; const int pos = (CPR == 16) ? (c ^ kswz) : ((c & ~7) | ((c & 7) ^ kswz)); *(u32x4*)(sK + ldsoffK + rh * 32 * KSTR + pos * 8) = rk[i]; }
+#pragma unroll
+      for (int i = 0; i < 4; ++i) *(u32x4*)(sV + ldsoffV + i * 32 * 64) = rv[i];
       __syncthreads();
       if (more) {
 #pragma unroll
@@ -463,7 +471,9 @@
       for (int ks = 0; ks < KS; ++ks) {
 #pragma unroll
         for (int kj = 0; kj < 4; ++kj) {
-          const bf16x8 ka = ld8(sK + (kj * 16 + l15) * KSTR + ks * 32 + g * 8);
+          const int kc = ks * 4 + g;
+          const int kpos = (CPR == 16) ? (kc ^ l15) : ((kc & ~7) | ((kc & 7) ^ ((l15 >> 1) & 7)));
+          const bf16x8 ka = ld8(sK + (kj * 16 + l15) * KSTR + kpos * 8);
           st[0][kj] = mma(ka, qf[0][ks], st[0][kj]);
           st[1][kj] = mma(ka, qf[1][ks], st[1][kj]);
         }
@@ -482,10 +492,11 @@
         const float alpha = __builtin_amdgcn_exp2f((mrun[qi] - mnew) * sc);
         mrun[qi] = mnew;
         float ps = 0.f;
+        const float mneg = -mnew * sc;
 #pragma unroll
         for (int kj = 0; kj < 4; ++kj)
 #pragma unroll
-          for (int r = 0; r < 4; ++r) { const float pv = __builtin_amdgcn_exp2f((st[qi][kj][r] - mnew) * sc); st[qi][kj][r] = pv; ps += pv; }
+          for (int r = 0; r < 4; ++r) { const float pv = __builtin_amdgcn_exp2f(fmaf(st[qi][kj][r], sc, mneg)); st[qi][kj][r] = pv; ps += pv; }
         lrun[qi] = lrun[qi] * alpha + ps;
 #pragma unroll
         for (int dj = 0; dj < 8; ++dj) { ot[qi][dj][0] *= alpha; ot[qi][dj][1] *= alpha; ot[qi][dj][2] *= alpha; ot[qi][dj][3] *= alpha; }
@@ -502,8 +513,7 @@
       for (int kk = 0; kk < 2; ++kk)
 #pragma unroll
         for (int dj = 0; dj < 8; ++dj) {
-          const u16* vp = sV + (dj * 16 + l15) * 72 + kk * 32 + g * 4;
-          const bf16x8 va = ld44(vp, vp + 16);
+          const bf16x8 va = ld8(sV + (dj * 16 + l15) * 64 + (((kk * 4 + g) ^ ((l15 >> 1) & 7)) * 8));
           ot[0][dj] = mma(va, pf[0][kk], ot[0][dj]);
           ot[1][dj] = mma(va, pf[1][kk], ot[1][dj]);
           if ((dj & 3) == 3) __builtin_amdgcn_sched_barrier(0);
@@ -521,7 +531,7 @@
 
 DI void gdn_chunk_phase(const P& p, int j, char* smem_raw) {
   const int bid = opaque_bid();
-  char* const ws = opaque_ptr(p.ws);
+  char* const ws = opaque_ptr(as_global(p.ws));
   u16* sK = (u16*)smem_raw;
   float* sA = (float*)(smem_raw + 17408);
   float* sG = (float*)(smem_raw + 17408 + 32768);
@@ -532,8 +542,8 @@
   u16* Tbuf = (u16*)(ws + WS_R + R_TBUF);
   const float* gbuf = (const float*)(ws + WS_R + R_GBUF);
   float* gcb = (float*)(ws + WS_R + R_GCB); float* betab = (float*)(ws + WS_R + R_BETA);
-  const float* conv = p.in[17] + (size_t)j * 3 * 3072;
-  const float* a_log = p.in[18] + j * 16; const float* dt_bias = p.in[19] + j * 16;
+  const float* conv = GIN(17) + (size_t)j * 3 * 3072;
+  const float* a_log = GIN(18) + j * 16; const float* dt_bias = GIN(19) + j * 16;
   for (int unit = bid; unit < 2560; unit += gridDim.x) {
     const int cgi = unit >> 3, h = unit & 7;
     int c, nch; if (cgi < 64) { c = cgi & 3; nch = 4; } else { c = (cgi - 64) & 31; nch = 32; }
@@ -645,7 +655,7 @@
 
 DI void gdn_scan_phase(const P& p, int j, char* smem_raw) {
   const int bid = opaque_bid();
-  char* const ws = opaque_ptr(p.ws);
+  char* const ws = opaque_ptr(as_global(p.ws));
   u16* sK = (u16*)smem_raw;
   u16* sKT = sK + 64 * 136;
   u16* sVT = sKT + 128 * 72;
@@ -666,7 +676,7 @@
     const int cgb = seq < 16 ? seq * 4 : 64 + (seq - 16) * 32;
     f32x4 S[2][2];
     if (seq >= 16) {
-      const float* s0 = p.in[2 + dir] + (((size_t)(seq - 16) * 2 + j) * 8 + h) * 16384;
+      const float* s0 = GIN(2 + dir) + (((size_t)(seq - 16) * 2 + j) * 8 + h) * 16384;
 #pragma unroll
       for (int dt = 0; dt < 2; ++dt)
 #pragma unroll
@@ -825,7 +835,7 @@
         for (int et = 0; et < 2; ++et) st4bf(sST + (et * 16 + l15) * 136 + w * 32 + dt * 16 + g * 4, S[dt][et][0], S[dt][et][1], S[dt][et][2], S[dt][et][3]);
     }
     if (seq < 16) {
-      float* so = p.out + (dir ? O_SB : O_SF) + (((size_t)seq * 2 + j) * 8 + h) * 16384;
+      float* so = GOUT + (dir ? O_SB : O_SF) + (((size_t)seq * 2 + j) * 8 + h) * 16384;
 #pragma unroll
       for (int dt = 0; dt < 2; ++dt)
 #pragma unroll
@@ -906,11 +916,11 @@
   __shared__ uint4 xb_words;
   if (threadIdx.x == 0) xb_words = make_uint4(0u, 0u, 0u, 0u);
   __syncthreads();
-  (void)xcd_barrier_post((unsigned*)(p.ws + WS_BAR), (volatile LAS unsigned*)&xb_words);
-#define GSYNC() do { XcdBarrier xb_; xb_.bar = (unsigned*)(opaque_ptr(p.ws) + WS_BAR); xb_.x = xb_xcc_id(); xb_.st = (volatile LAS unsigned*)&xb_words; xcd_barrier(xb_); } while (0)
+  (void)xcd_barrier_post((unsigned*)(as_global(p.ws) + WS_BAR), (volatile LAS unsigned*)&xb_words);
+#define GSYNC() do { XcdBarrier xb_; xb_.bar = (unsigned*)(opaque_ptr(as_global(p.ws)) + WS_BAR); xb_.x = xb_xcc_id(); xb_.st = (volatile LAS unsigned*)&xb_words; xcd_barrier(xb_); } while (0)
   const int bid0 = opaque_bid();
   {
-  char* const ws0 = opaque_ptr(p.ws);
+  char* const ws0 = opaque_ptr(as_global(p.ws));
   float* mods = (float*)(ws0 + WS_MODS);
   float* ropeT = (float*)(ws0 + WS_ROPE);
   float* cosG = ropeT, *sinG = ropeT + 2048, *cosM = ropeT + 4096, *sinM = ropeT + 5120;
@@ -924,12 +934,12 @@
       __syncthreads();
       for (int e = tid; e < 9 * 128; e += 256) {
         const int ci = e >> 7, k = ks * 128 + (e & 127);
-        const float v = ci == 0 ? p.in[9][k] : p.in[8][(ci - 1) * 1024 + k];
+        const float v = ci == 0 ? GIN(9)[k] : GIN(8)[(ci - 1) * 1024 + k];
         sc[e] = v / (1.f + expf(-v));
       }
       __syncthreads();
       const int col = tid & 63, kg = tid >> 6;
-      const float* wp = p.in[12] + ((size_t)layer * 1024 + ks * 128 + kg * 32) * 6144 + cgp * 64 + col;
+      const float* wp = GIN(12) + ((size_t)layer * 1024 + ks * 128 + kg * 32) * 6144 + cgp * 64 + col;
       float acc[9];
 #pragma unroll
       for (int ci = 0; ci < 9; ++ci) acc[ci] = 0.f;
@@ -944,7 +954,7 @@
       __syncthreads();
       if (kg == 0) {
         const int n = cgp * 64 + col;
-        const float bias = ks == 0 ? p.in[13][(size_t)layer * 6144 + n] : 0.f;
+        const float bias = ks == 0 ? GIN(13)[(size_t)layer * 6144 + n] : 0.f;
 #pragma unroll
         for (int ci = 0; ci < 9; ++ci) {
           const float s = red[col * 9 + ci] + red[(64 + col) * 9 + ci] + red[(128 + col) * 9 + ci] + red[(192 + col) * 9 + ci] + bias;
@@ -957,7 +967,8 @@
       for (int e = tid; e < 1024; e += 256) { const int pos = e >> 4, f = e & 15; const float fr = powf(10000.f, -(float)f / 16.f); const float a = (float)pos * fr; cosM[e] = cosf(a); sinM[e] = sinf(a); }
     }
   }
-  grid.sync();
+  if (gridDim.x == 0x7fffffffu) grid.sync();
+  GSYNC();
   {
     const float* part = (const float*)(ws0 + WS_R);
     for (int e = bid0 * 256 + tid; e < 221184; e += G * 256) {
@@ -974,7 +985,7 @@
   for (int layer = 0; layer < 4; ++layer) {
     const int kind = layer % 3, j = layer / 3;
     const int bid = opaque_bid();
-    char* const ws = opaque_ptr(p.ws);
+    char* const ws = opaque_ptr(as_global(p.ws));
     float* mods = (float*)(ws + WS_MODS);
     float* ropeT = (float*)(ws + WS_ROPE);
     float* cosG = ropeT, *sinG = ropeT + 2048, *cosM = ropeT + 4096, *sinM = ropeT + 5120;
@@ -985,28 +996,28 @@
     char* R = ws + WS_R;
     const float* lmods = mods + (size_t)layer * 9 * 6144;
     {
-      for (int it = bid; it < 5120; it += G) norm_rows(p, layer, layer == 0, it, p.in[10] + layer * 1024, 0, 1);
+      for (int it = bid; it < 5120; it += G) norm_rows(p, layer, layer == 0, it, GIN(10) + layer * 1024, 0, 1);
       float* sT = (float*)smem;
       for (int it = bid; it < 2048; it += G) {
-        if (it < 1024) convert_tile(p.in[14] + (size_t)layer * 1024 * 4096, 1024, 4096, wmlp, it, 0, sT);
-        else convert_tile(p.in[15] + (size_t)layer * 4096 * 1024, 4096, 1024, wmlp + 4194304, it - 1024, 0, sT);
+        if (it < 1024) convert_tile(GIN(14) + (size_t)layer * 1024 * 4096, 1024, 4096, wmlp, it, 0, sT);
+        else convert_tile(GIN(15) + (size_t)layer * 4096 * 1024, 4096, 1024, wmlp + 4194304, it - 1024, 0, sT);
       }
       if (kind == 0) {
         for (int it = bid; it < 1056 + 256; it += G) {
-          if (it < 1056) convert_tile(p.in[16] + (size_t)j * 1024 * 4128, 1024, 4128, wmix + WM_IN, it, 0, sT);
-          else convert_tile(p.in[21] + (size_t)j * 1024 * 1024, 1024, 1024, wmix + WM_OUT, it - 1056, 0, sT);
+          if (it < 1056) convert_tile(GIN(16) + (size_t)j * 1024 * 4128, 1024, 4128, wmix + WM_IN, it, 0, sT);
+          else convert_tile(GIN(21) + (size_t)j * 1024 * 1024, 1024, 1024, wmix + WM_OUT, it - 1056, 0, sT);
         }
       } else if (kind == 1) {
         for (int it = bid; it < 192 + 144 + 128 + 256; it += G) {
-          if (it < 192) convert_tile(p.in[22], 1024, 704, wmix + WM_IN, it, 0, sT);
-          else if (it < 336) convert_tile(p.in[25], 384, 1536, wmix + WM_UQ, it - 192, 1, sT);
-          else if (it < 464) convert_tile(p.in[26], 256, 2048, wmix + WM_UKV, it - 336, 0, sT);
-          else convert_tile(p.in[31], 1024, 1024, wmix + WM_OUT, it - 464, 0, sT);
+          if (it < 192) convert_tile(GIN(22), 1024, 704, wmix + WM_IN, it, 0, sT);
+          else if (it < 336) convert_tile(GIN(25), 384, 1536, wmix + WM_UQ, it - 192, 1, sT);
+          else if (it < 464) convert_tile(GIN(26), 256, 2048, wmix + WM_UKV, it - 336, 0, sT);
+          else convert_tile(GIN(31), 1024, 1024, wmix + WM_OUT, it - 464, 0, sT);
         }
       } else {
         for (int it = bid; it < 384 + 256; it += G) {
-          if (it < 384) convert_tile(p.in[32], 1024, 1536, wmix + WM_IN, it, 0, sT);
-          else convert_tile(p.in[35], 1024, 1024, wmix + WM_OUT, it - 384, 0, sT);
+          if (it < 384) convert_tile(GIN(32), 1024, 1536, wmix + WM_IN, it, 0, sT);
+          else convert_tile(GIN(35), 1024, 1024, wmix + WM_OUT, it - 384, 0, sT);
         }
         u16* Kg = (u16*)(R + R_KG); u16* Vg = (u16*)(R + R_VTG);
         const int tid = opaque_tid();
@@ -1015,7 +1026,7 @@
           const int ch = tid;
           float kv[8], vv[8];
 #pragma unroll
-          for (int e = 0; e < 8; ++e) { kv[e] = p.in[6][((size_t)b * 512 + s0 + e) * 256 + ch]; vv[e] = p.in[7][((size_t)b * 512 + s0 + e) * 256 + ch]; }
+          for (int e = 0; e < 8; ++e) { kv[e] = GIN(6)[((size_t)b * 512 + s0 + e) * 256 + ch]; vv[e] = GIN(7)[((size_t)b * 512 + s0 + e) * 256 + ch]; }
 #pragma unroll
           for (int e = 0; e < 8; ++e) Kg[(size_t)(NPROMPT + b * 2560 + s0 + e) * 256 + ch] = f2bf(kv[e]);
           u32x4 o; o[0] = pack2(vv[0], vv[1]); o[1] = pack2(vv[2], vv[3]); o[2] = pack2(vv[4], vv[5]); o[3] = pack2(vv[6], vv[7]);
@@ -1037,7 +1048,7 @@
       GSYNC();
       {
         const u16* pr = (const u16*)(R + R_PROJ);
-        const float* on = p.in[20] + j * 128;
+        const float* on = GIN(20) + j * 128;
         const int tid = opaque_tid();
         for (int t = bid; t < NTOK; t += G) {
           const int h = tid >> 5, c = (tid & 31) * 4;
@@ -1078,7 +1089,7 @@
             ss = wave_sum(ss);
             float rs = rsqrtf(ss * (1.f / 384.f) + EPS);
 #pragma unroll
-            for (int e = 0; e < 6; ++e) cq[(size_t)t * 384 + lane + 64 * e] = f2bf(v[e] * rs * p.in[23][lane + 64 * e]);
+            for (int e = 0; e < 6; ++e) cq[(size_t)t * 384 + lane + 64 * e] = f2bf(v[e] * rs * GIN(23)[lane + 64 * e]);
             const int kvrow = kvrow_of_tok(t);
             float wv[4]; ss = 0.f;
 #pragma unroll
@@ -1087,14 +1098,14 @@
             rs = rsqrtf(ss * (1.f / 256.f) + EPS);
 #pragma unroll
             for (int e = 0; e < 4; ++e) {
-              const float o = wv[e] * rs * p.in[24][lane + 64 * e];
+              const float o = wv[e] * rs * GIN(24)[lane + 64 * e];
               ckv[(size_t)kvrow * 256 + lane + 64 * e] = f2bf(o);
-              if (t < NPROMPT) p.out[O_CKV + (size_t)t * 256 + lane + 64 * e] = o;
+              if (t < NPROMPT) GOUT[O_CKV + (size_t)t * 256 + lane + 64 * e] = o;
             }
             const float x = pr[640 + lane];
             ss = wave_sum(x * x);
-            float kr = x * rsqrtf(ss * (1.f / 64.f) + EPS) * p.in[30][lane];
-            if (t < NPROMPT) p.out[O_KR + (size_t)t * 64 + lane] = kr;
+            float kr = x * rsqrtf(ss * (1.f / 64.f) + EPS) * GIN(30)[lane];
+            if (t < NPROMPT) GOUT[O_KR + (size_t)t * 64 + lane] = kr;
             else {
               const int s = (t - NPROMPT) & 2047;
               const int pos = lane < 32 ? (s >> 6) : (s & 63);
@@ -1109,8 +1120,8 @@
             const int r = row - NTOK; const int b = r >> 9, s = r & 511;
             const int kvrow = NPROMPT + b * 2560 + s;
 #pragma unroll
-            for (int e = 0; e < 4; ++e) ckv[(size_t)kvrow * 256 + lane + 64 * e] = f2bf(p.in[4][((size_t)b * 512 + s) * 256 + lane + 64 * e]);
-            const u16 kb = f2bf(p.in[5][((size_t)b * 512 + s) * 64 + lane]);
+            for (int e = 0; e < 4; ++e) ckv[(size_t)kvrow * 256 + lane + 64 * e] = f2bf(GIN(4)[((size_t)b * 512 + s) * 256 + lane + 64 * e]);
+            const u16 kb = f2bf(GIN(5)[((size_t)b * 512 + s) * 64 + lane]);
 #pragma unroll
             for (int hh = 0; hh < 8; ++hh) Km[(size_t)kvrow * 1536 + hh * 192 + 128 + lane] = kb;
           }
@@ -1118,9 +1129,9 @@
       }
       GSYNC();
       {
-        EpiMlaUq e1; e1.Q = (u16*)(R + R_Q); e1.gnope = p.in[27]; e1.grope = p.in[28]; e1.cosT = cosM; e1.sinT = sinM;
+        EpiMlaUq e1; e1.Q = (u16*)(R + R_Q); e1.gnope = GIN(27); e1.grope = GIN(28); e1.cosT = cosM; e1.sinT = sinM;
         for (int it = bid; it < 160 * 12; it += G) { const int mt = it / 12, nt = it % 12; gemm_tile<8>((const u16*)(R + R_CQ), 384, wmix + WM_UQ, 384, 384, mt * 128, nt * 128, (u16*)smem, e1); }
-        EpiMlaUkv e2; e2.Kb = (u16*)(R + R_KM); e2.Vt = (u16*)(R + R_VTM); e2.gnope = p.in[29];
+        EpiMlaUkv e2; e2.Kb = (u16*)(R + R_KM); e2.Vt = (u16*)(R + R_VTM); e2.gnope = GIN(29);
         for (int it = bid; it < 192 * 16; it += G) { const int mt = it / 16, nt = it % 16; gemm_tile<8>((const u16*)(R + R_CKV), 256, wmix + WM_UKV, 256, 256, mt * 128, nt * 128, (u16*)smem, e2); }
       }
       GSYNC();
@@ -1128,7 +1139,7 @@
       GSYNC();
     } else {
       {
-        EpiGqaIn epi; epi.Q = (u16*)(R + R_Q); epi.Kb = (u16*)(R + R_KG); epi.Vt = (u16*)(R + R_VTG); epi.qg = p.in[33]; epi.kg = p.in[34]; epi.cosT = cosG; epi.sinT = sinG; epi.out = p.out;
+        EpiGqaIn epi; epi.Q = (u16*)(R + R_Q); epi.Kb = (u16*)(R + R_KG); epi.Vt = (u16*)(R + R_VTG); epi.qg = GIN(33); epi.kg = GIN(34); epi.cosT = cosG; epi.sinT = sinG; epi.out = GOUT;
         for (int it = bid; it < 160 * 12; it += G) { const int mt = it / 12, nt = it % 12; gemm_tile<8>(hbuf, 1024, wmix + WM_IN, 1024, 1024, mt * 128, nt * 128, (u16*)smem, epi); }
       }
       GSYNC();
@@ -1139,12 +1150,12 @@
     for (int it = bid; it < 160 * 8; it += G) {
       const int mt = it >> 3, nt = it & 7; const int m0 = mt * 128;
       EpiResid epi;
-      epi.xin = (layer == 0) ? (m0 < NPROMPT ? p.in[0] : p.in[1] - (size_t)NPROMPT * 1024) : p.out;
-      epi.xout = p.out; epi.gate = lmods + (size_t)cond_of(m0) * 6144 + 2 * 1024;
+      epi.xin = (layer == 0) ? (m0 < NPROMPT ? GIN(0) : GIN(1) - (size_t)NPROMPT * 1024) : GOUT;
+      epi.xout = GOUT; epi.gate = lmods + (size_t)cond_of(m0) * 6144 + 2 * 1024;
       gemm_tile<4>(obuf, 1024, wmix + WM_OUT, 1024, 1024, m0, nt * 128, (u16*)smem, epi);
     }
     GSYNC();
-    for (int it = bid; it < 5120; it += G) norm_rows(p, layer, false, it, p.in[11] + layer * 1024, 3, 4);
+    for (int it = bid; it < 5120; it += G) norm_rows(p, layer, false, it, GIN(11) + layer * 1024, 3, 4);
     GSYNC();
     {
       EpiMlpIn epi; epi.abuf = (u16*)(R + R_ABUF);
@@ -1153,7 +1164,7 @@
     GSYNC();
     for (int it = bid; it < 160 * 8; it += G) {
       const int mt = it >> 3, nt = it & 7; const int m0 = mt * 128;
-      EpiResid epi; epi.xin = p.out; epi.xout = p.out; epi.gate = lmods + (size_t)cond_of(m0) * 6144 + 5 * 1024;
+      EpiResid epi; epi.xin = GOUT; epi.xout = GOUT; epi.gate = lmods + (size_t)cond_of(m0) * 6144 + 5 * 1024;
       gemm_tile<4>((const u16*)(R + R_ABUF), 4096, wmlp + 4194304, 4096, 4096, m0, nt * 128, (u16*)smem, epi);
     }
     GSYNC();
```

Result: faster. 5.753 ms (-3.2%).
